# Kernel tuning notes

Measured on AMD Instinct MI355X. Metric: run time of the kernel, lower is better.

The kernel has to match this reference:

```python
"""Hybrid decoder layer: macaron SwiGLU pair around a gated parallel token-mixing block.

One layer computes
  x <- x + 1/2 * SwiGLU_1(RMSNorm(x))
  h  = RMSNorm(x)
  one combined projection h @ w_in -> [stick-breaking q,k,v | dilated q,k,v | memory-attn q | 3 branch gates]
  A: stick-breaking attention (6 heads, strictly causal, no softmax, no positions)
  B: LongNet dilated sliding-window softmax attention (3 groups x 2 heads with (w,d) = (128,1),(512,4),(2048,16)),
     QK-norm + shared T5 relative bias; the groups are combined per position by their softmax denominators
  C: cross-attention into 256 memory tokens (4 heads, QK-norm)
  each branch -> D_MODEL, merged by per-channel sigmoid gates from h, then one output projection
  x <- x + merged @ w_out
  x <- x + 1/2 * SwiGLU_2(RMSNorm(x))
Inputs: x (BATCH, SEQ, D_MODEL), mem (BATCH, 256, D_MODEL), weights. Output: (BATCH, SEQ, D_MODEL).
"""
import math
import jax
import jax.numpy as jnp
from jax import lax
import numpy as np

D_MODEL = 1024
BATCH = 4
SEQ = 8192
DEPTH = 1

HEAD_DIM = 64
N_SB_HEADS = 6
DIL_GROUPS = ((128, 1), (512, 4), (2048, 16))
HG = 2
N_DIL_HEADS = HG * len(DIL_GROUPS)
N_X_HEADS = 4
N_MEM = 256
D_FF = 2816
N_BUCKETS = 32
MAX_DISTANCE = 2048
Q_BLOCK = 128
EPS = 1e-6
N_BRANCH = 3
SB_W = N_SB_HEADS * HEAD_DIM
DIL_W = N_DIL_HEADS * HEAD_DIM
DIL_OUT_W = HG * HEAD_DIM
X_W = N_X_HEADS * HEAD_DIM
IN_COLS = 3 * SB_W + 3 * DIL_W + X_W + N_BRANCH * D_MODEL


def _rmsnorm(x, g):
    xf = x.astype(jnp.float32)
    y = xf * lax.rsqrt(jnp.mean(xf * xf, axis=-1, keepdims=True) + EPS)
    return (y * g.astype(jnp.float32)).astype(x.dtype)


def _swiglu(h, w_gu, w_down):
    a, b = jnp.split(h @ w_gu, 2, axis=-1)
    return (jax.nn.silu(a) * b) @ w_down


def _t5_bucket(dist):
    max_exact = N_BUCKETS // 2
    nf = jnp.maximum(dist, 1).astype(jnp.float32)
    large = max_exact + (jnp.log(nf / max_exact) / math.log(MAX_DISTANCE / max_exact)
                         * (N_BUCKETS - max_exact)).astype(jnp.int32)
    large = jnp.minimum(large, N_BUCKETS - 1)
    return jnp.where(dist < max_exact, dist, large)


def _stick_breaking(q, k, v):
    B, S, H, Dh = q.shape
    scale = 1.0 / math.sqrt(Dh)
    s_pos = jnp.arange(S, dtype=jnp.int32)

    def block(t0):
        qb = lax.dynamic_slice_in_dim(q, t0, Q_BLOCK, axis=1)
        z = jnp.einsum('bqhd,bkhd->bhqk', qb, k).astype(jnp.float32) * scale
        t = t0 + jnp.arange(Q_BLOCK, dtype=jnp.int32)
        causal = (s_pos[None, :] < t[:, None])[None, None]
        log_beta = jax.nn.log_sigmoid(z)
        log_keep = jnp.where(causal, jax.nn.log_sigmoid(-z), 0.0)
        after = lax.cumsum(log_keep, axis=3, reverse=True) - log_keep
        a = jnp.where(causal, jnp.exp(log_beta + after), 0.0)
        return jnp.einsum('bhqk,bkhd->bqhd', a.astype(v.dtype), v)

    starts = jnp.arange(S // Q_BLOCK, dtype=jnp.int32) * Q_BLOCK
    o = lax.map(block, starts)
    return o.transpose(1, 0, 2, 3, 4).reshape(B, S, H * Dh)


def _dilated_attention(q, k, v, rel_bias):
    B, S, _, Dh = q.shape
    qs = [q[:, :, g * HG:(g + 1) * HG] for g in range(len(DIL_GROUPS))]
    ks = [k[:, :, g * HG:(g + 1) * HG] for g in range(len(DIL_GROUPS))]
    vs = [v[:, :, g * HG:(g + 1) * HG] for g in range(len(DIL_GROUPS))]
    dists, biases = [], []
    for g, (w, d) in enumerate(DIL_GROUPS):
        dist = d * jnp.arange(w // d + 1, dtype=jnp.int32)
        dists.append(dist)
        tbl = rel_bias[:, g * HG:(g + 1) * HG].astype(jnp.float32)
        biases.append(tbl[_t5_bucket(dist)].T)

    def block(t0):
        t = t0 + jnp.arange(Q_BLOCK, dtype=jnp.int32)
        outs, lses = [], []
        for g in range(len(DIL_GROUPS)):
            qb = lax.dynamic_slice_in_dim(qs[g], t0, Q_BLOCK, axis=1)
            idx = t[:, None] - dists[g][None, :]
            valid = idx >= 0
            idx = jnp.maximum(idx, 0)
            kg = ks[g][:, idx]
            vg = vs[g][:, idx]
            logits = jnp.einsum('bqhd,bqkhd->bhqk', qb, kg).astype(jnp.float32)
            logits = logits + biases[g][None, :, None, :]
            logits = jnp.where(valid[None, None], logits, -jnp.inf)
            lse = jax.nn.logsumexp(logits, axis=-1)
            p = jnp.exp(logits - lse[..., None])
            outs.append(jnp.einsum('bhqk,bqkhd->bqhd', p.astype(vg.dtype), vg).astype(jnp.float32))
            lses.append(lse)
        wts = jax.nn.softmax(jnp.stack(lses, axis=0), axis=0)
        wts = wts.transpose(0, 1, 3, 2)[..., None]
        o = jnp.sum(wts * jnp.stack(outs, axis=0), axis=0)
        return o.astype(q.dtype).reshape(B, Q_BLOCK, HG * Dh)

    starts = jnp.arange(S // Q_BLOCK, dtype=jnp.int32) * Q_BLOCK
    o = lax.map(block, starts)
    return o.transpose(1, 0, 2, 3).reshape(B, S, HG * Dh)


def _memory_attention(q, mk, mv):
    B, S, H, Dh = q.shape
    logits = jnp.einsum('bshd,bmhd->bhsm', q, mk).astype(jnp.float32)
    p = jax.nn.softmax(logits, axis=-1)
    o = jnp.einsum('bhsm,bmhd->bshd', p.astype(mv.dtype), mv)
    return o.reshape(B, S, H * Dh)


def setup_inputs(seed: int = 0) -> dict:
    key = jax.random.key(seed)
    ks = jax.random.split(key, 24)
    f32 = jnp.float32

    def w(k, shape, fan_in, mult=1.0):
        return jax.random.normal(k, shape, f32) * (mult * fan_in ** -0.5)

    def gain(k, shape):
        return 1.0 + 0.05 * jax.random.normal(k, shape, f32)

    return {
        "x": jax.random.normal(ks[0], (BATCH, SEQ, D_MODEL), f32),
        "mem": jax.random.normal(ks[1], (BATCH, N_MEM, D_MODEL), f32),
        "rel_bias": 0.2 * jax.random.normal(ks[2], (N_BUCKETS, N_DIL_HEADS), f32),
        "ffn1_norm": gain(ks[3], (DEPTH, D_MODEL)),
        "ffn1_w_gu": w(ks[4], (DEPTH, D_MODEL, 2 * D_FF), D_MODEL),
        "ffn1_w_down": w(ks[5], (DEPTH, D_FF, D_MODEL), D_FF),
        "mix_norm": gain(ks[6], (DEPTH, D_MODEL)),
        "mem_norm": gain(ks[7], (DEPTH, D_MODEL)),
        "w_in": w(ks[8], (DEPTH, D_MODEL, IN_COLS), D_MODEL),
        "w_mem_kv": w(ks[9], (DEPTH, D_MODEL, 2 * X_W), D_MODEL),
        "dil_q_gain": gain(ks[10], (DEPTH, HEAD_DIM)),
        "dil_k_gain": gain(ks[11], (DEPTH, HEAD_DIM)),
        "x_q_gain": gain(ks[12], (DEPTH, HEAD_DIM)),
        "x_k_gain": gain(ks[13], (DEPTH, HEAD_DIM)),
        "w_br_sb": w(ks[14], (DEPTH, SB_W, D_MODEL), SB_W),
        "w_br_dil": w(ks[15], (DEPTH, DIL_OUT_W, D_MODEL), DIL_OUT_W),
        "w_br_x": w(ks[16], (DEPTH, X_W, D_MODEL), X_W),
        "w_out": w(ks[17], (DEPTH, D_MODEL, D_MODEL), D_MODEL),
        "ffn2_norm": gain(ks[18], (DEPTH, D_MODEL)),
        "ffn2_w_gu": w(ks[19], (DEPTH, D_MODEL, 2 * D_FF), D_MODEL),
        "ffn2_w_down": w(ks[20], (DEPTH, D_FF, D_MODEL), D_FF),
    }


def reference(x, mem, rel_bias, ffn1_norm, ffn1_w_gu, ffn1_w_down, mix_norm, mem_norm, w_in,
              w_mem_kv, dil_q_gain, dil_k_gain, x_q_gain, x_k_gain, w_br_sb, w_br_dil, w_br_x,
              w_out, ffn2_norm, ffn2_w_gu, ffn2_w_down):
    B, S, D = x.shape
    M = mem.shape[1]
    scale = 1.0 / math.sqrt(HEAD_DIM)
    split_at = [int(i) for i in np.cumsum([SB_W, SB_W, SB_W, DIL_W, DIL_W, DIL_W, X_W])]
    for l in range(DEPTH):
        x = x + 0.5 * _swiglu(_rmsnorm(x, ffn1_norm[l]), ffn1_w_gu[l], ffn1_w_down[l])

        h = _rmsnorm(x, mix_norm[l])
        proj = h @ w_in[l]
        q_sb, k_sb, v_sb, q_d, k_d, v_d, q_x, gates = jnp.split(proj, split_at, axis=-1)

        o_sb = _stick_breaking(q_sb.reshape(B, S, N_SB_HEADS, HEAD_DIM),
                               k_sb.reshape(B, S, N_SB_HEADS, HEAD_DIM),
                               v_sb.reshape(B, S, N_SB_HEADS, HEAD_DIM))

        qd = _rmsnorm(q_d.reshape(B, S, N_DIL_HEADS, HEAD_DIM), dil_q_gain[l]) * scale
        kd = _rmsnorm(k_d.reshape(B, S, N_DIL_HEADS, HEAD_DIM), dil_k_gain[l])
        o_dil = _dilated_attention(qd, kd, v_d.reshape(B, S, N_DIL_HEADS, HEAD_DIM), rel_bias)

        mn = _rmsnorm(mem, mem_norm[l])
        mk, mv = jnp.split(mn @ w_mem_kv[l], 2, axis=-1)
        mk = _rmsnorm(mk.reshape(B, M, N_X_HEADS, HEAD_DIM), x_k_gain[l])
        mv = mv.reshape(B, M, N_X_HEADS, HEAD_DIM)
        qx = _rmsnorm(q_x.reshape(B, S, N_X_HEADS, HEAD_DIM), x_q_gain[l]) * scale
        o_x = _memory_attention(qx, mk, mv)

        g = jax.nn.sigmoid(gates.astype(jnp.float32)).reshape(B, S, N_BRANCH, D).astype(x.dtype)
        merged = (g[:, :, 0] * (o_sb @ w_br_sb[l])
                  + g[:, :, 1] * (o_dil @ w_br_dil[l])
                  + g[:, :, 2] * (o_x @ w_br_x[l]))
        x = x + merged @ w_out[l]

        x = x + 0.5 * _swiglu(_rmsnorm(x, ffn2_norm[l]), ffn2_w_gu[l], ffn2_w_down[l])
    return x
```

## Files before the change

kernel.hip:

```cpp
#include <hip/hip_runtime.h>
#include <cstdint>
#include <cstdio>

constexpr int NB = 4, S = 8192, D = 1024, M = NB * S;
constexpr int FF = 2816, NGU = 2 * FF;
constexpr int HD = 64;
constexpr int NQKV = 2560, NGATE = 3072, INCOLS = NQKV + NGATE;
constexpr int NMEM = 256, MROWS = NB * NMEM;
constexpr int NOC = 768;
constexpr float EPS = 1e-6f;
constexpr float LOG2E = 1.4426950408889634f;
constexpr float QSCALE = 0.125f * LOG2E;

typedef unsigned short bf16_t;
__device__ __forceinline__ float bf2f(bf16_t v) { return __uint_as_float(((unsigned)v) << 16); }
__device__ __forceinline__ bf16_t f2bf(float f) { unsigned u = __float_as_uint(f); return (bf16_t)((u + 0x7fffu + ((u >> 16) & 1u)) >> 16); }

constexpr size_t MiB = 1u << 20;
constexpr size_t WS_CTL = 0, CTL_ZERO_BYTES = 1 * MiB;
constexpr size_t WS_SS1 = 256 * 1024, WS_SS2 = 384 * 1024, WS_RSTD0 = 512 * 1024, WS_BIAS = 768 * 1024;
constexpr size_t WS_WGU1 = 2 * MiB, WS_WD1 = 13 * MiB, WS_WIN = 19 * MiB, WS_WGU2 = 30 * MiB, WS_WD2 = 41 * MiB, WS_WOUT = 47 * MiB, WS_WSB = 49 * MiB, WS_WDIL = 50 * MiB, WS_WX = 51 * MiB;
constexpr size_t WS_MK = 54 * MiB, WS_MVT = 55 * MiB;
constexpr size_t WS_XB = 64 * MiB;
constexpr size_t WS_BIG = 128 * MiB;
constexpr size_t WS_G = 288 * MiB;
constexpr size_t WS_END = 480 * MiB;
static_assert(WS_WGU1 + (size_t)NGU * D * 2 <= WS_WD1 && WS_WD1 + (size_t)D * FF * 2 <= WS_WIN && WS_WIN + (size_t)INCOLS * D * 2 <= WS_WGU2 && WS_WGU2 + (size_t)NGU * D * 2 <= WS_WD2 &&
              WS_WD2 + (size_t)D * FF * 2 <= WS_WOUT && WS_WOUT + (size_t)D * D * 2 <= WS_WSB && WS_XB + (size_t)M * D * 2 <= WS_BIG && WS_BIG + (size_t)M * NQKV * 2 <= WS_G && WS_G + (size_t)M * NGATE * 2 <= WS_END, "d_ws map");

__device__ const unsigned char T5B[3][129] = {
 {0,1,2,3,4,5,6,7,8,9,10,11,12,13,14,15,16,16,16,16,16,16,17,17,17,17,17,17,17,17,18,18,18,18,18,18,18,18,18,18,19,19,19,19,19,19,19,19,19,19,19,19,19,19,20,20,20,20,20,20,20,20,20,20,20,20,20,20,20,20,20,20,20,21,21,21,21,21,21,21,21,21,21,21,21,21,21,21,21,21,21,21,21,21,21,21,21,21,21,22,22,22,22,22,22,22,22,22,22,22,22,22,22,22,22,22,22,22,22,22,22,22,22,22,22,22,22,22,22},
 {0,4,8,12,16,16,17,17,18,18,19,19,19,19,20,20,20,20,20,21,21,21,21,21,21,22,22,22,22,22,22,22,22,22,23,23,23,23,23,23,23,23,23,23,23,23,24,24,24,24,24,24,24,24,24,24,24,24,24,24,24,24,25,25,25,25,25,25,25,25,25,25,25,25,25,25,25,25,25,25,25,25,25,26,26,26,26,26,26,26,26,26,26,26,26,26,26,26,26,26,26,26,26,26,26,26,26,26,26,26,26,26,26,27,27,27,27,27,27,27,27,27,27,27,27,27,27,27,27},
 {0,16,18,19,20,21,21,22,22,23,23,23,24,24,24,24,25,25,25,25,25,26,26,26,26,26,26,26,26,27,27,27,27,27,27,27,27,27,27,28,28,28,28,28,28,28,28,28,28,28,28,28,29,29,29,29,29,29,29,29,29,29,29,29,29,29,29,29,29,29,30,30,30,30,30,30,30,30,30,30,30,30,30,30,30,30,30,30,30,30,30,30,30,30,30,31,31,31,31,31,31,31,31,31,31,31,31,31,31,31,31,31,31,31,31,31,31,31,31,31,31,31,31,31,31,31,31,31,31}};

struct Ptrs {
    const float *x, *mem, *rel_bias, *ffn1_norm, *ffn1_w_gu, *ffn1_w_down, *mix_norm, *mem_norm, *w_in, *w_mem_kv,
                *dil_q_gain, *dil_k_gain, *x_q_gain, *x_k_gain, *w_br_sb, *w_br_dil, *w_br_x, *w_out, *ffn2_norm, *ffn2_w_gu, *ffn2_w_down;
    float* out; unsigned char* ws;
};

namespace nv {
__global__ void __launch_bounds__(256) rowprep(const float* x, bf16_t* XB, float* RSTD) {
    const int row = blockIdx.x * 4 + (threadIdx.x >> 6), lane = threadIdx.x & 63;
    const float* xr = x + (size_t)row * D; float s = 0.f;
    for (int c = lane; c < D; c += 64) { const float v = xr[c]; s += v * v; XB[(size_t)row * D + c] = f2bf(v); }
    for (int o = 1; o < 64; o <<= 1) s += __shfl_xor(s, o);
    if (lane == 0) RSTD[row] = 1.0f / sqrtf(s * (1.0f / D) + EPS);
}
__global__ void bias_tab(const float* rel_bias, float* BIAS) {
    const int i = threadIdx.x; if (i >= 129) return;
    for (int g = 0; g < 3; ++g) for (int hh = 0; hh < 2; ++hh) BIAS[(g * 2 + hh) * 129 + i] = rel_bias[T5B[g][i] * 6 + g * 2 + hh] * LOG2E;
}
__device__ __forceinline__ void tile_mm(float (&acc)[4][4], const bf16_t* A, int lda, const float* W, int ldw, int wcol, const float* gain, int K, int row0, float* sA, float* sB) {
    const int tid = threadIdx.x, ty = tid >> 4, tx = tid & 15;
    for (int k0 = 0; k0 < K; k0 += 16) {
        { const int r = tid >> 2, kk = (tid & 3) * 4; const bf16_t* ap = A + (size_t)(row0 + r) * lda + k0 + kk;
          for (int i = 0; i < 4; ++i) sA[(kk + i) * 65 + r] = bf2f(ap[i]); }
        { const int k = tid >> 4, n = (tid & 15) * 4; const float g = gain ? gain[k0 + k] : 1.0f; const float* wp = W + (size_t)(k0 + k) * ldw + wcol + n;
          for (int j = 0; j < 4; ++j) sB[k * 64 + n + j] = wp[j] * g; }
        __syncthreads();
#pragma unroll
        for (int k = 0; k < 16; ++k) { float a[4], b[4];
#pragma unroll
            for (int i = 0; i < 4; ++i) a[i] = sA[k * 65 + ty * 4 + i];
#pragma unroll
            for (int j = 0; j < 4; ++j) b[j] = sB[k * 64 + tx * 4 + j];
#pragma unroll
            for (int i = 0; i < 4; ++i)
#pragma unroll
                for (int j = 0; j < 4; ++j) acc[i][j] += a[i] * b[j]; }
        __syncthreads();
    }
}
#define NV_TILE_DECL __shared__ float sA[16 * 65]; __shared__ float sB[16 * 64]; const int tid = threadIdx.x, ty = tid >> 4, tx = tid & 15; const int row0 = blockIdx.y * 64, col0 = blockIdx.x * 64;
#define NV_ZERO(a) for (int i = 0; i < 4; ++i) for (int j = 0; j < 4; ++j) a[i][j] = 0.f;

__global__ void __launch_bounds__(256) ffn_up(const bf16_t* A, const float* W, const float* gain, const float* RSTD, const float* SS, bf16_t* H) {
    NV_TILE_DECL; float a[4][4], b[4][4]; NV_ZERO(a); NV_ZERO(b);
    tile_mm(a, A, D, W, NGU, col0, gain, D, row0, sA, sB);
    tile_mm(b, A, D, W, NGU, FF + col0, gain, D, row0, sA, sB);
    for (int i = 0; i < 4; ++i) { const int row = row0 + ty * 4 + i; const float r = RSTD ? RSTD[row] : 1.0f / sqrtf(SS[row] * (1.0f / D) + EPS);
        for (int j = 0; j < 4; ++j) { const float av = a[i][j] * r, bv = b[i][j] * r; const float h = av / (1.0f + __expf(-av)) * bv; H[(size_t)row * FF + col0 + tx * 4 + j] = f2bf(h); } }
}
__global__ void __launch_bounds__(256) gemm_res(const bf16_t* A, int lda, int K, const float* W, const float* res, float alpha, float* out, bf16_t* XB, float* SS) {
    NV_TILE_DECL; float a[4][4]; NV_ZERO(a);
    tile_mm(a, A, lda, W, D, col0, nullptr, K, row0, sA, sB);
    for (int i = 0; i < 4; ++i) { const int row = row0 + ty * 4 + i; float s = 0.f;
        for (int j = 0; j < 4; ++j) { const size_t o = (size_t)row * D + col0 + tx * 4 + j; const float v = res[o] + alpha * a[i][j]; out[o] = v; if (XB) XB[o] = f2bf(v); s += v * v; }
        if (SS) { s += __shfl_xor(s, 1); s += __shfl_xor(s, 2); s += __shfl_xor(s, 4); s += __shfl_xor(s, 8); if (tx == 0) atomicAdd(SS + row, s); } }
}
__global__ void __launch_bounds__(256) win(const bf16_t* A, const float* W, const float* gain, const float* SS, const float* gq, const float* gk, const float* gxq, bf16_t* QKV, bf16_t* G) {
    NV_TILE_DECL; float a[4][4]; NV_ZERO(a);
    tile_mm(a, A, D, W, INCOLS, col0, gain, D, row0, sA, sB);
    const int head = col0 / 64;
    for (int i = 0; i < 4; ++i) { const int row = row0 + ty * 4 + i; const float r = 1.0f / sqrtf(SS[row] * (1.0f / D) + EPS); float s = 0.f;
        for (int j = 0; j < 4; ++j) { a[i][j] *= r; s += a[i][j] * a[i][j]; }
        s += __shfl_xor(s, 1); s += __shfl_xor(s, 2); s += __shfl_xor(s, 4); s += __shfl_xor(s, 8);
        const float hr = 1.0f / sqrtf(s * (1.0f / HD) + EPS);
        for (int j = 0; j < 4; ++j) { const int d = tx * 4 + j; float v = a[i][j];
            if (head >= 40) { G[(size_t)row * NGATE + (col0 - NQKV) + d] = f2bf(1.0f / (1.0f + __expf(-v))); continue; }
            if (head < 6) v *= QSCALE;
            else if (head >= 18 && head < 24) v = v * hr * gq[d] * QSCALE;
            else if (head >= 24 && head < 30) v = v * hr * gk[d];
            else if (head >= 36) v = v * hr * gxq[d] * QSCALE;
            QKV[(size_t)row * NQKV + col0 + d] = f2bf(v); } }
}
__global__ void __launch_bounds__(512) memkv(const float* mem, const float* gmem, const float* W, const float* gxk, bf16_t* MK, bf16_t* MVT) {
    __shared__ float sx[D]; __shared__ float red[8];
    const int row = blockIdx.x, tid = threadIdx.x, lane = tid & 63, w = tid >> 6; float s = 0.f;
    for (int c = tid; c < D; c += 512) { const float v = mem[(size_t)row * D + c]; s += v * v; sx[c] = v * gmem[c]; }
    for (int o = 1; o < 64; o <<= 1) s += __shfl_xor(s, o);
    if (lane == 0) red[w] = s; __syncthreads();
    float tot = 0.f; for (int i = 0; i < 8; ++i) tot += red[i];
    const float r = 1.0f / sqrtf(tot * (1.0f / D) + EPS);
    float acc = 0.f; for (int k = 0; k < D; ++k) acc += sx[k] * W[(size_t)k * 512 + tid];
    acc *= r;
    const int b = row / NMEM, m = row % NMEM, head = w & 3, d = lane;
    if (w < 4) { float q = acc * acc; for (int o = 1; o < 64; o <<= 1) q += __shfl_xor(q, o);
        MK[(size_t)row * 256 + head * 64 + d] = f2bf(acc / sqrtf(q * (1.0f / HD) + EPS) * gxk[d]); }
    else MVT[((size_t)(b * 4 + head) * 64 + d) * NMEM + m] = f2bf(acc);
}
__device__ __forceinline__ void load_row64(float (&v)[64], const bf16_t* p) {
    const uint4* p4 = (const uint4*)p;
#pragma unroll
    for (int i = 0; i < 8; ++i) { const uint4 u = p4[i]; const unsigned w[4] = {u.x, u.y, u.z, u.w};
#pragma unroll
        for (int j = 0; j < 4; ++j) { v[i * 8 + j * 2] = __uint_as_float(w[j] << 16); v[i * 8 + j * 2 + 1] = __uint_as_float(w[j] & 0xffff0000u); } }
}
__global__ void __launch_bounds__(64) sb_attn(const bf16_t* QKV, bf16_t* OC) {
    const int t = blockIdx.x * 64 + threadIdx.x, h = blockIdx.y, b = blockIdx.z;
    float q[64], o[64]; load_row64(q, QKV + (size_t)(b * S + t) * NQKV + h * 64);
#pragma unroll
    for (int d = 0; d < 64; ++d) o[d] = 0.f;
    float after = 0.f;
    for (int s = blockIdx.x * 64 + 62; s >= 0; --s) {
        const bf16_t* kp = QKV + (size_t)(b * S + s) * NQKV + 384 + h * 64; const bf16_t* vp = kp + 384;
        float kv[64]; load_row64(kv, kp); float z = 0.f;
#pragma unroll
        for (int d = 0; d < 64; ++d) z += q[d] * kv[d];
        const float e = exp2f(-fabsf(z)), l2 = log2f(1.0f + e), sp = fmaxf(z, 0.f) + l2, lb = z - sp;
        const bool on = s < t; const float a = on ? exp2f(lb + after) : 0.f; if (on) after -= sp;
        load_row64(kv, vp);
#pragma unroll
        for (int d = 0; d < 64; ++d) o[d] += a * kv[d];
    }
    bf16_t* op = OC + (size_t)(b * S + t) * NOC + h * 64;
#pragma unroll
    for (int d = 0; d < 64; ++d) op[d] = f2bf(o[d]);
}
__global__ void __launch_bounds__(64) dil_attn(const bf16_t* QKV, const float* BIAS, bf16_t* OC) {
    const int t = blockIdx.x * 64 + threadIdx.x, hh = blockIdx.y, b = blockIdx.z;
    float o[64];
#pragma unroll
    for (int d = 0; d < 64; ++d) o[d] = 0.f;
    float mx = -1e30f, Z = 0.f;
    for (int g = 0; g < 3; ++g) { const int dl = g == 0 ? 1 : (g == 1 ? 4 : 16); const int head = g * 2 + hh;
        float q[64]; load_row64(q, QKV + (size_t)(b * S + t) * NQKV + 1152 + head * 64);
        for (int i = 0; i <= 128; ++i) { const int pos = t - dl * i; if (pos < 0) break;
            const bf16_t* kp = QKV + (size_t)(b * S + pos) * NQKV + 1536 + head * 64; float kv[64]; load_row64(kv, kp); float z = 0.f;
#pragma unroll
            for (int d = 0; d < 64; ++d) z += q[d] * kv[d];
            z += BIAS[(g * 2 + hh) * 129 + i];
            const float mn = fmaxf(mx, z), al = exp2f(mx - mn), p = exp2f(z - mn); mx = mn; Z = Z * al + p;
            load_row64(kv, kp + 384);
#pragma unroll
            for (int d = 0; d < 64; ++d) o[d] = o[d] * al + p * kv[d]; } }
    const float rz = 1.0f / Z; bf16_t* op = OC + (size_t)(b * S + t) * NOC + 384 + hh * 64;
#pragma unroll
    for (int d = 0; d < 64; ++d) op[d] = f2bf(o[d] * rz);
}
__global__ void __launch_bounds__(64) mem_attn(const bf16_t* QKV, const bf16_t* MK, const bf16_t* MVT, bf16_t* OC) {
    const int t = blockIdx.x * 64 + threadIdx.x, head = blockIdx.y, b = blockIdx.z;
    float q[64], o[64]; load_row64(q, QKV + (size_t)(b * S + t) * NQKV + 2304 + head * 64);
#pragma unroll
    for (int d = 0; d < 64; ++d) o[d] = 0.f;
    float mx = -1e30f, Z = 0.f;
    for (int m = 0; m < NMEM; ++m) { float kv[64]; load_row64(kv, MK + (size_t)(b * NMEM + m) * 256 + head * 64); float z = 0.f;
#pragma unroll
        for (int d = 0; d < 64; ++d) z += q[d] * kv[d];
        const float mn = fmaxf(mx, z), al = exp2f(mx - mn), p = exp2f(z - mn); mx = mn; Z = Z * al + p;
#pragma unroll
        for (int d = 0; d < 64; ++d) o[d] = o[d] * al + p * bf2f(MVT[((size_t)(b * 4 + head) * 64 + d) * NMEM + m]); }
    const float rz = 1.0f / Z; bf16_t* op = OC + (size_t)(b * S + t) * NOC + 512 + head * 64;
#pragma unroll
    for (int d = 0; d < 64; ++d) op[d] = f2bf(o[d] * rz);
}
__global__ void __launch_bounds__(256) merge(const bf16_t* OC, const float* Wsb, const float* Wdil, const float* Wx, bf16_t* G) {
    NV_TILE_DECL; float a0[4][4], a1[4][4], a2[4][4]; NV_ZERO(a0); NV_ZERO(a1); NV_ZERO(a2);
    tile_mm(a0, OC, NOC, Wsb, D, col0, nullptr, 384, row0, sA, sB);
    tile_mm(a1, OC + 384, NOC, Wdil, D, col0, nullptr, 128, row0, sA, sB);
    tile_mm(a2, OC + 512, NOC, Wx, D, col0, nullptr, 256, row0, sA, sB);
    for (int i = 0; i < 4; ++i) { const int row = row0 + ty * 4 + i;
        for (int j = 0; j < 4; ++j) { bf16_t* gp = G + (size_t)row * NGATE + col0 + tx * 4 + j;
            const float v = bf2f(gp[0]) * a0[i][j] + bf2f(gp[D]) * a1[i][j] + bf2f(gp[2 * D]) * a2[i][j]; gp[0] = f2bf(v); } }
}
}

namespace pg8 {
#define PG8_LAS __attribute__((address_space(3)))
typedef short bf16x8 __attribute__((ext_vector_type(8)));
typedef float f32x4 __attribute__((ext_vector_type(4)));
typedef float f32x2 __attribute__((ext_vector_type(2)));
typedef unsigned u32x4 __attribute__((ext_vector_type(4)));
typedef unsigned u32x2 __attribute__((ext_vector_type(2)));
constexpr int BM = 256, BK = 64, HALF = 128, HTB = HALF * BK * 2  , STAGE_BYTES = 8 * HTB, NXCD = 8, WGM = 8;

__host__ __device__ __forceinline__ int lds_byte(int r, int c) { const int st = (r >> 4) * 2 + (c >> 5), rr = r & 15, cc = c & 31, ob = rr * 64 + cc * 2; return st * 1024 + (ob ^ (((ob >> 9) & 1) << 5)); }
__host__ __device__ __forceinline__ void stage_rc(int b, int& R, int& C) { const int st = b / 1024, sb = b % 1024, swz = sb ^ (((sb >> 9) & 1) << 5); R = (st >> 1) * 16 + swz / 64; C = (st & 1) * 32 + (swz % 64) / 2; }
__host__ __device__ __forceinline__ int perm32(int rho) { const int n = rho >> 4, i = rho & 15; return 8 * (i >> 2) + 4 * n + (i & 3); }

struct Unit { int pm, pn; };
struct Gemm { const bf16_t* A; const bf16_t* Bt; int M, N, K, lda; };

struct StaticOrder {
    int nM, nN, nwg, G, c;
    __host__ __device__ void init(int M_, int N_, int G_, int c_) { nM = M_ / BM; nN = N_ / BM; nwg = nM * nN; G = G_; c = c_; }
    __host__ __device__ bool next(int i, Unit& u) const {
        const long L = (long)i * G + c; if (L >= nwg) return false;
        int wgid = (int)L; { const int q = nwg / NXCD, r = nwg % NXCD, xcd = wgid % NXCD, off = wgid / NXCD; wgid = (xcd < r ? xcd * (q + 1) : r * (q + 1) + (xcd - r) * q) + off; }
        const int nig = WGM * nN, gid = wgid / nig, fm = gid * WGM, gsz = (nM - fm) < WGM ? (nM - fm) : WGM;
        u.pm = fm + ((wgid % nig) % gsz); u.pn = (wgid % nig) / gsz; return true;
    }
};

typedef float f32x2_t __attribute__((ext_vector_type(2))); typedef __bf16 bf16x2_t __attribute__((ext_vector_type(2)));
__device__ __forceinline__ unsigned cvt_pk_bf16(float lo, float hi) { const f32x2_t v = {lo, hi}; return __builtin_bit_cast(unsigned, __builtin_convertvector(v, bf16x2_t)); }
__device__ __forceinline__ float fast_sigmoid(float v) { return __builtin_amdgcn_rcpf(1.0f + __builtin_amdgcn_exp2f(-LOG2E * v)); }
__device__ __forceinline__ float row_rstd(const float* rstd, const float* ss, int row) { return rstd ? rstd[row] : 1.0f / sqrtf(ss[row] * (1.0f / D) + EPS); }

struct EpiFfnUp {
    static constexpr bool PERM = true;
    bf16_t* H; const float* rstd; const float* ss;
    __device__ __forceinline__ void operator()(const f32x4 (&acc)[2][2][4][2], const Unit& u, int wr, int wc, int fr, int fq) const {
        const int row0 = u.pm * BM + wr * 64 + fr, col0 = u.pn * 128 + wc * 32 + 8 * fq;
#pragma unroll
        for (int ai = 0; ai < 2; ++ai)
#pragma unroll
            for (int m = 0; m < 4; ++m) { const int row = row0 + ai * HALF + m * 16; const float r = row_rstd(rstd, ss, row); float h[8];
#pragma unroll
                for (int n = 0; n < 2; ++n)
#pragma unroll
                    for (int i = 0; i < 4; ++i) { const float a = acc[ai][0][m][n][i] * r, b = acc[ai][1][m][n][i] * r; h[n * 4 + i] = a * fast_sigmoid(a) * b; }
                u32x4 w; w.x = cvt_pk_bf16(h[0], h[1]); w.y = cvt_pk_bf16(h[2], h[3]); w.z = cvt_pk_bf16(h[4], h[5]); w.w = cvt_pk_bf16(h[6], h[7]);
                *(u32x4*)(H + (size_t)row * FF + col0) = w; }
    }
};
struct EpiRes {
    static constexpr bool PERM = false;
    const float* res; float* out; bf16_t* xb; float* ss; float alpha;
    __device__ __forceinline__ void operator()(const f32x4 (&acc)[2][2][4][2], const Unit& u, int wr, int wc, int fr, int fq) const {
        const int row0 = u.pm * BM + wr * 64 + fr, col0 = u.pn * BM + wc * 32 + 4 * fq;
#pragma unroll
        for (int ai = 0; ai < 2; ++ai)
#pragma unroll
            for (int m = 0; m < 4; ++m) { const int row = row0 + ai * HALF + m * 16; const size_t off = (size_t)row * D + col0; float s = 0.f; f32x4 rv[2][2];
#pragma unroll
                for (int bj = 0; bj < 2; ++bj)
#pragma unroll
                    for (int n = 0; n < 2; ++n) rv[bj][n] = *(const f32x4*)(res + off + bj * HALF + n * 16);
#pragma unroll
                for (int bj = 0; bj < 2; ++bj)
#pragma unroll
                    for (int n = 0; n < 2; ++n) { const f32x4 o = rv[bj][n] + acc[ai][bj][m][n] * alpha; *(f32x4*)(out + off + bj * HALF + n * 16) = o;
                        s += (o[0] * o[0] + o[1] * o[1]) + (o[2] * o[2] + o[3] * o[3]);
                        if (xb) { u32x2 w; w.x = cvt_pk_bf16(o[0], o[1]); w.y = cvt_pk_bf16(o[2], o[3]); *(u32x2*)(xb + off + bj * HALF + n * 16) = w; } }
                if (ss) { s += __shfl_xor(s, 16); s += __shfl_xor(s, 32); if (fq == 0) atomicAdd(ss + row, s); }
                asm volatile("" ::: "memory"); }
    }
};
struct EpiWin {
    static constexpr bool PERM = true;
    bf16_t* QKV; bf16_t* G; const float* ss1; const float *gq, *gk, *gxq;
    __device__ __forceinline__ void operator()(const f32x4 (&acc)[2][2][4][2], const Unit& u, int wr, int wc, int fr, int fq) const {
        const int row0 = u.pm * BM + wr * 64 + fr;
        if (u.pn >= 10) {
            const int col0 = (u.pn - 10) * BM + wc * 32 + 8 * fq;
#pragma unroll
            for (int ai = 0; ai < 2; ++ai)
#pragma unroll
                for (int m = 0; m < 4; ++m) { const int row = row0 + ai * HALF + m * 16; const float r = row_rstd(nullptr, ss1, row);
#pragma unroll
                    for (int bj = 0; bj < 2; ++bj) { const f32x4 v0 = acc[ai][bj][m][0] * r, v1 = acc[ai][bj][m][1] * r; u32x4 w;
                        w.x = cvt_pk_bf16(fast_sigmoid(v0[0]), fast_sigmoid(v0[1])); w.y = cvt_pk_bf16(fast_sigmoid(v0[2]), fast_sigmoid(v0[3]));
                        w.z = cvt_pk_bf16(fast_sigmoid(v1[0]), fast_sigmoid(v1[1])); w.w = cvt_pk_bf16(fast_sigmoid(v1[2]), fast_sigmoid(v1[3]));
                        *(u32x4*)(G + (size_t)row * NGATE + col0 + bj * HALF) = w; } }
            return;
        }
        const int head = 4 * u.pn + wc;
        const bool norm = (head >= 18 && head < 30) || head >= 36;
        const float* gain = (head >= 18 && head < 24) ? gq : (head >= 24 && head < 30) ? gk : (head >= 36) ? gxq : nullptr;
        const float cs = (head < 6 || (head >= 18 && head < 24) || head >= 36) ? QSCALE : 1.0f;
        f32x4 mul[2][2];
#pragma unroll
        for (int bj = 0; bj < 2; ++bj)
#pragma unroll
            for (int n = 0; n < 2; ++n) { f32x4 g = {1.f, 1.f, 1.f, 1.f}; if (gain) g = *(const f32x4*)(gain + 32 * bj + 8 * fq + 4 * n); mul[bj][n] = g * cs; }
#pragma unroll
        for (int ai = 0; ai < 2; ++ai)
#pragma unroll
            for (int m = 0; m < 4; ++m) { const int row = row0 + ai * HALF + m * 16; const float r = row_rstd(nullptr, ss1, row); f32x4 v[2][2]; float s = 0.f;
#pragma unroll
                for (int bj = 0; bj < 2; ++bj)
#pragma unroll
                    for (int n = 0; n < 2; ++n) { v[bj][n] = acc[ai][bj][m][n] * r; const f32x4 t = v[bj][n]; s += (t[0] * t[0] + t[1] * t[1]) + (t[2] * t[2] + t[3] * t[3]); }
                float hr = 1.0f;
                if (norm) { s += __shfl_xor(s, 16); s += __shfl_xor(s, 32); hr = 1.0f / sqrtf(s * (1.0f / HD) + EPS); }
#pragma unroll
                for (int bj = 0; bj < 2; ++bj) { const f32x4 v0 = v[bj][0] * mul[bj][0] * hr, v1 = v[bj][1] * mul[bj][1] * hr; u32x4 w;
                    w.x = cvt_pk_bf16(v0[0], v0[1]); w.y = cvt_pk_bf16(v0[2], v0[3]); w.z = cvt_pk_bf16(v1[0], v1[1]); w.w = cvt_pk_bf16(v1[2], v1[3]);
                    *(u32x4*)(QKV + (size_t)row * NQKV + head * 64 + bj * 32 + 8 * fq) = w; } }
    }
};
template <int STEP> struct EpiBranch {
    static constexpr bool PERM = false;
    bf16_t* G; float* macc;
    __device__ __forceinline__ void operator()(const f32x4 (&acc)[2][2][4][2], const Unit& u, int wr, int wc, int fr, int fq) const {
        const int row0 = u.pm * BM + wr * 64 + fr, col0 = u.pn * BM + wc * 32 + 4 * fq;
#pragma unroll
        for (int ai = 0; ai < 2; ++ai)
#pragma unroll
            for (int m = 0; m < 4; ++m) { const int row = row0 + ai * HALF + m * 16;
#pragma unroll
                for (int bj = 0; bj < 2; ++bj)
#pragma unroll
                    for (int n = 0; n < 2; ++n) { const int col = col0 + bj * HALF + n * 16; bf16_t* gp = G + (size_t)row * NGATE + col; float* mp = macc + (size_t)row * D + col;
                        const u32x2 gw = *(const u32x2*)(gp + STEP * D);
                        const f32x4 g = {__uint_as_float(gw.x << 16), __uint_as_float(gw.x & 0xffff0000u), __uint_as_float(gw.y << 16), __uint_as_float(gw.y & 0xffff0000u)};
                        f32x4 v = g * acc[ai][bj][m][n];
                        if (STEP > 0) v += *(const f32x4*)mp;
                        if (STEP < 2) *(f32x4*)mp = v;
                        else { u32x2 w; w.x = cvt_pk_bf16(v[0], v[1]); w.y = cvt_pk_bf16(v[2], v[3]); *(u32x2*)gp = w; } }
                asm volatile("" ::: "memory"); }
    }
};

template <class Epi, class Sched>
__device__ __forceinline__ void gemm_phase(PG8_LAS unsigned char* lds, const Gemm g, const Sched& S, const Epi& E, const int wid  ) {
    int lane; asm volatile("v_mbcnt_lo_u32_b32 %0, -1, 0\n\tv_mbcnt_hi_u32_b32 %0, -1, %0" : "=v"(lane));
    const int tid = wid * 64 + lane, wr = wid >> 2, wc = wid & 3, fr = lane & 15, fq = lane >> 4;
    const int K = g.K, nt = K / BK, lda = g.lda;
    unsigned voffA[2], voffB[2];
#pragma unroll
    for (int i = 0; i < 2; ++i) { int R, C; stage_rc(tid * 16 + i * 8192, R, C); const int Rb = Epi::PERM ? ((R & ~31) + perm32(R & 31)) : R;
        voffA[i] = (unsigned)(R * lda + C) * 2u; voffB[i] = (unsigned)(Rb * K + C) * 2u; }
    const size_t kstep = (size_t)(BK * 2);
    const size_t hsA = (size_t)HALF * lda * 2, hsB = (size_t)HALF * K * 2;
    const size_t tsA = 2 * hsA, tsB = 2 * hsB;
    const unsigned ldsw = (unsigned)wid * 1024u;
    const int aoff = lds_byte(wr * 64 + fr, fq * 8), boff = lds_byte(wc * 32 + fr, fq * 8);
#define PG8_SA(b, h) (((b) * 2 + (h)) * HTB)
#define PG8_SB(b, h) ((4 + (b) * 2 + (h)) * HTB)
#define PG8_STAGE(bufoff, gbase, voff) do { _Pragma("unroll") for (int _i = 0; _i < 2; ++_i) \
        __builtin_amdgcn_global_load_lds((const unsigned*)((const char*)(gbase) + (voff)[_i]), (PG8_LAS unsigned*)(lds + (bufoff) + ldsw + _i * 8192), 16, 0, 0); } while (0)
#define PG8_LDA(dst, b, h) do { _Pragma("unroll") for (int m = 0; m < 4; ++m) _Pragma("unroll") for (int k = 0; k < 2; ++k) dst[m][k] = *(const PG8_LAS bf16x8*)(lds + PG8_SA(b, h) + aoff + m * 2048 + k * 1024); } while (0)
#define PG8_LDB(dst, b, h) do { _Pragma("unroll") for (int n = 0; n < 2; ++n) _Pragma("unroll") for (int k = 0; k < 2; ++k) dst[n][k] = *(const PG8_LAS bf16x8*)(lds + PG8_SB(b, h) + boff + n * 2048 + k * 1024); } while (0)
#define PG8_MMA(ai, bj, At, Bt) do { __builtin_amdgcn_s_setprio(1); _Pragma("unroll") for (int m = 0; m < 4; ++m) _Pragma("unroll") for (int n = 0; n < 2; ++n) _Pragma("unroll") for (int k = 0; k < 2; ++k) \
        acc[ai][bj][m][n] = __builtin_amdgcn_mfma_f32_16x16x32_bf16(Bt[n][k], At[m][k], acc[ai][bj][m][n], 0, 0, 0); __builtin_amdgcn_s_setprio(0); } while (0)
#define PG8_WAIT_V(n) asm volatile("s_waitcnt vmcnt(" #n ")" ::: "memory")
#define PG8_WAIT_L(n) asm volatile("s_waitcnt lgkmcnt(" #n ")" ::: "memory")
#define PG8_BAR __builtin_amdgcn_s_barrier()
#define PG8_SCHED __builtin_amdgcn_sched_barrier(0)
    Unit cur, nxt; int ui = 0;
    if (!S.next(0, cur)) return;
    f32x4 acc[2][2][4][2];
#pragma unroll
    for (int a = 0; a < 2; ++a)
#pragma unroll
        for (int b = 0; b < 2; ++b)
#pragma unroll
            for (int m = 0; m < 4; ++m)
#pragma unroll
                for (int n = 0; n < 2; ++n) acc[a][b][m][n] = (f32x4){0.f, 0.f, 0.f, 0.f};
    bf16x8 At[4][2], B0[2][2], B1[2][2];
    const char* cA = (const char*)g.A + (size_t)cur.pm * tsA; const char* cB = (const char*)g.Bt + (size_t)cur.pn * tsB;
    PG8_STAGE(PG8_SB(0, 0), cB, voffB); PG8_STAGE(PG8_SB(0, 1), cB + hsB, voffB); PG8_STAGE(PG8_SA(0, 0), cA, voffA); PG8_STAGE(PG8_SA(0, 1), cA + hsA, voffA);
    if (wr == 1) PG8_BAR;
    PG8_WAIT_V(2); PG8_BAR;
    PG8_STAGE(PG8_SB(1, 0), cB + kstep, voffB); PG8_STAGE(PG8_SA(1, 0), cA + kstep, voffA); PG8_STAGE(PG8_SB(1, 1), cB + hsB + kstep, voffB);
    PG8_WAIT_V(6); PG8_BAR;
    for (;;) {
        const bool has_next = S.next(ui + 1, nxt);
        const char* nA = has_next ? (const char*)g.A + (size_t)nxt.pm * tsA : cA; const char* nB = has_next ? (const char*)g.Bt + (size_t)nxt.pn * tsB : cB;
        for (int t = 0; t < nt; t += 2) {
            const bool last = (t == nt - 2);
            const char* a1 = cA + (size_t)(t + 1) * kstep;
            const char* a2 = last ? nA : cA + (size_t)(t + 2) * kstep; const char* b2 = last ? nB : cB + (size_t)(t + 2) * kstep;
            const char* a3 = a2 + kstep; const char* b3 = b2 + kstep;
            PG8_LDB(B0, 0, 0); PG8_LDB(B1, 0, 1); PG8_SCHED; PG8_LDA(At, 0, 0); PG8_STAGE(PG8_SA(1, 1), a1 + hsA, voffA);
            PG8_WAIT_V(8); PG8_WAIT_L(0); PG8_BAR; PG8_MMA(0, 0, At, B0); PG8_MMA(0, 1, At, B1); PG8_BAR; PG8_SCHED;
            PG8_LDA(At, 0, 1); PG8_STAGE(PG8_SB(0, 0), b2, voffB); PG8_STAGE(PG8_SB(0, 1), b2 + hsB, voffB); PG8_STAGE(PG8_SA(0, 0), a2, voffA);
            PG8_WAIT_V(8); PG8_WAIT_L(0); PG8_BAR; PG8_MMA(1, 0, At, B0); PG8_MMA(1, 1, At, B1); PG8_BAR; PG8_SCHED;
            PG8_LDB(B0, 1, 0); PG8_LDB(B1, 1, 1); PG8_SCHED; PG8_LDA(At, 1, 0); PG8_STAGE(PG8_SA(0, 1), a2 + hsA, voffA);
            PG8_WAIT_V(8); PG8_WAIT_L(0); PG8_BAR; PG8_MMA(0, 0, At, B0); PG8_MMA(0, 1, At, B1); PG8_BAR; PG8_SCHED;
            PG8_LDA(At, 1, 1); PG8_STAGE(PG8_SB(1, 0), b3, voffB); PG8_STAGE(PG8_SB(1, 1), b3 + hsB, voffB); PG8_STAGE(PG8_SA(1, 0), a3, voffA);
            PG8_WAIT_V(8); PG8_WAIT_L(0); PG8_BAR; PG8_MMA(1, 0, At, B0); PG8_MMA(1, 1, At, B1); PG8_BAR; PG8_SCHED;
        }
        if (wr == 0) PG8_BAR;
        E(acc, cur, wr, wc, fr, fq);
        if (!has_next) break;
#pragma unroll
        for (int a = 0; a < 2; ++a)
#pragma unroll
            for (int b = 0; b < 2; ++b)
#pragma unroll
                for (int m = 0; m < 4; ++m)
#pragma unroll
                    for (int n = 0; n < 2; ++n) acc[a][b][m][n] = (f32x4){0.f, 0.f, 0.f, 0.f};
        cur = nxt; cA = nA; cB = nB; ++ui;
        if (wr == 1) PG8_BAR;
    }
    PG8_WAIT_V(0);
    PG8_BAR;
#undef PG8_SA
#undef PG8_SB
#undef PG8_STAGE
#undef PG8_LDA
#undef PG8_LDB
#undef PG8_MMA
#undef PG8_WAIT_V
#undef PG8_WAIT_L
#undef PG8_BAR
#undef PG8_SCHED
}
}

namespace att {
#define ATT_LAS __attribute__((address_space(3)))
typedef short bf16x8 __attribute__((ext_vector_type(8)));
typedef short s16x4 __attribute__((ext_vector_type(4)));
typedef float f32x16 __attribute__((ext_vector_type(16)));
typedef unsigned u32x2 __attribute__((ext_vector_type(2)));
typedef unsigned u32x4 __attribute__((ext_vector_type(4)));
constexpr int KSTRIDE = 144, KSTAGE = 32 * KSTRIDE;
constexpr int VSTRIDE = 192, VSTAGE = 32 * VSTRIDE;
constexpr int WSTAGE = KSTAGE + VSTAGE;
constexpr int TBLN = 132;
constexpr int LDS_TBL = 0, LDS_VST = 4096, LDS_BYTES = LDS_VST + 8 * WSTAGE;
constexpr float NEG = -1e30f;
__device__ __forceinline__ int crow(int r, int hi) { return (r & 3) + 8 * (r >> 2) + 4 * hi; }
typedef float f32x2_t __attribute__((ext_vector_type(2))); typedef __bf16 bf16x2_t __attribute__((ext_vector_type(2)));
__device__ __forceinline__ unsigned cvtpk(float lo, float hi) { const f32x2_t v = {lo, hi}; return __builtin_bit_cast(unsigned, __builtin_convertvector(v, bf16x2_t)); }

__device__ __forceinline__ void load_frag4(bf16x8 (&f)[4], const bf16_t* rowp, int hi) {
#pragma unroll
    for (int d0 = 0; d0 < 4; ++d0) f[d0] = *(const bf16x8*)(rowp + d0 * 16 + hi * 8);
}
__device__ __forceinline__ f32x16 qk_tile(const bf16x8 (&kf)[4], const bf16x8 (&qf)[4]) {
    f32x16 s = {0.f, 0.f, 0.f, 0.f, 0.f, 0.f, 0.f, 0.f, 0.f, 0.f, 0.f, 0.f, 0.f, 0.f, 0.f, 0.f};
#pragma unroll
    for (int d0 = 0; d0 < 4; ++d0) s = __builtin_amdgcn_mfma_f32_32x32x16_bf16(kf[d0], qf[d0], s, 0, 0, 0);
    return s;
}
struct TileRegs { u32x4 k[4], v[4]; };
template <class KRow, class VRow> __device__ __forceinline__ void load_tile(TileRegs& t, KRow krow, VRow vrow, int lane) {
#pragma unroll
    for (int j = 0; j < 4; ++j) { const int r = 8 * j + (lane >> 3); t.k[j] = *(const u32x4*)(krow(r) + (lane & 7) * 8); t.v[j] = *(const u32x4*)(vrow(r) + (lane & 7) * 8); }
}
__device__ __forceinline__ void stage_tile(ATT_LAS unsigned char* st, const TileRegs& t, int lane) {
#pragma unroll
    for (int j = 0; j < 4; ++j) { const int r = 8 * j + (lane >> 3);
        *(ATT_LAS u32x4*)(st + r * KSTRIDE + (lane & 7) * 16) = t.k[j]; *(ATT_LAS u32x4*)(st + KSTAGE + r * VSTRIDE + (lane & 7) * 16) = t.v[j]; }
}
__device__ __forceinline__ void read_kfrag(bf16x8 (&kf)[4], ATT_LAS const unsigned char* st, int lane) {
    ATT_LAS const unsigned char* p = st + (lane & 31) * KSTRIDE + (lane >> 5) * 16;
#pragma unroll
    for (int d0 = 0; d0 < 4; ++d0) kf[d0] = *(ATT_LAS const bf16x8*)(p + d0 * 32);
}
typedef short v4i16_t __attribute__((ext_vector_type(4)));
__device__ __forceinline__ s16x4 vtr(ATT_LAS const unsigned char* p) { return __builtin_bit_cast(s16x4, __builtin_amdgcn_ds_read_tr16_b64_v4i16((ATT_LAS v4i16_t*)p)); }
__device__ __forceinline__ void pv_lds(f32x16 (&o)[2], ATT_LAS const unsigned char* vb, const bf16x8 (&pw)[2]) {
#pragma unroll
    for (int s = 0; s < 2; ++s)
#pragma unroll
        for (int d0 = 0; d0 < 2; ++d0) { const s16x4 lo = vtr(vb + (16 * s) * VSTRIDE + 64 * d0), hi = vtr(vb + (16 * s + 8) * VSTRIDE + 64 * d0);
            const bf16x8 vf = {lo[0], lo[1], lo[2], lo[3], hi[0], hi[1], hi[2], hi[3]};
            o[d0] = __builtin_amdgcn_mfma_f32_32x32x16_bf16(vf, pw[s], o[d0], 0, 0, 0); }
}
__device__ __forceinline__ void pack_p(bf16x8 (&pw)[2], const f32x16& p) {
#pragma unroll
    for (int s = 0; s < 2; ++s) { u32x4 w; w.x = cvtpk(p[8 * s], p[8 * s + 1]); w.y = cvtpk(p[8 * s + 2], p[8 * s + 3]); w.z = cvtpk(p[8 * s + 4], p[8 * s + 5]); w.w = cvtpk(p[8 * s + 6], p[8 * s + 7]);
        pw[s] = __builtin_bit_cast(bf16x8, w); }
}
__device__ __forceinline__ void softmax_step(f32x16& p, float& m, float& zl, f32x16 (&o)[2]) {
    float tm = fmaxf(fmaxf(p[0], p[1]), fmaxf(p[2], p[3]));
#pragma unroll
    for (int r = 4; r < 16; r += 4) tm = fmaxf(tm, fmaxf(fmaxf(p[r], p[r + 1]), fmaxf(p[r + 2], p[r + 3])));
    tm = fmaxf(tm, __shfl_xor(tm, 32));
    const float mn = fmaxf(m, tm), al = __builtin_amdgcn_exp2f(m - mn); m = mn;
    float s = 0.f;
#pragma unroll
    for (int r = 0; r < 16; ++r) { p[r] = __builtin_amdgcn_exp2f(p[r] - mn); s += p[r]; }
    zl = zl * al + s;
#pragma unroll
    for (int d0 = 0; d0 < 2; ++d0)
#pragma unroll
        for (int r = 0; r < 16; ++r) o[d0][r] *= al;
}
__device__ __forceinline__ void store_o(const f32x16 (&o)[2], float scale, bf16_t* orow, int hi) {
#pragma unroll
    for (int d0 = 0; d0 < 2; ++d0)
#pragma unroll
        for (int g = 0; g < 4; ++g) { u32x2 w; w.x = cvtpk(o[d0][4 * g] * scale, o[d0][4 * g + 1] * scale); w.y = cvtpk(o[d0][4 * g + 2] * scale, o[d0][4 * g + 3] * scale);
            *(u32x2*)(orow + 32 * d0 + 8 * g + 4 * hi) = w; }
}

__device__ __forceinline__ void sb_unit(int id, const bf16_t* QKV, bf16_t* OC, ATT_LAS unsigned char* vst, int lane) {
    const int bh = id >> 8, qt = id & 255, b = bh / 6, h = bh - 6 * b, t0 = qt * 32, i = lane & 31, hi = lane >> 5;
    const bf16_t* base = QKV + (size_t)b * S * NQKV + h * 64;
    bf16x8 qf[4]; load_frag4(qf, base + (size_t)(t0 + i) * NQKV, hi);
    f32x16 o[2];
#pragma unroll
    for (int r = 0; r < 16; ++r) { o[0][r] = 0.f; o[1][r] = 0.f; }
    ATT_LAS const unsigned char* vb = vst + KSTAGE + (4 * hi + ((lane & 15) >> 2)) * VSTRIDE + ((lane >> 4) & 1) * 32 + (lane & 3) * 8;
    float c = 0.f;
    TileRegs tn;
    load_tile(tn, [&](int r) { return base + 384 + (size_t)(t0 + r) * NQKV; }, [&](int r) { return base + 768 + (size_t)(t0 + r) * NQKV; }, lane);
#pragma unroll 1
    for (int k0 = t0; ; k0 -= 32) {
        const TileRegs tc = tn;
        const bool more = k0 >= 32;
        if (more) { const int kn = k0 - 32; load_tile(tn, [&](int r) { return base + 384 + (size_t)(kn + r) * NQKV; }, [&](int r) { return base + 768 + (size_t)(kn + r) * NQKV; }, lane); }
        asm volatile("s_waitcnt lgkmcnt(0)" ::: "memory");
        stage_tile(vst, tc, lane);
        asm volatile("s_waitcnt lgkmcnt(0)" ::: "memory");
        bf16x8 kf[4]; read_kfrag(kf, vst, lane);
        f32x16 z = qk_tile(kf, qf);
        float w[16];
        const bool diag = (k0 == t0);
#pragma unroll
        for (int r = 0; r < 16; ++r) { const float zz = z[r], e = __builtin_amdgcn_exp2f(-fabsf(zz)), l2 = __builtin_amdgcn_logf(1.0f + e);
            float sp = fmaxf(zz, 0.f) + l2, lb = fminf(zz, 0.f) - l2;
            if (diag && !(crow(r, hi) < i)) { sp = 0.f; lb = NEG; }
            w[r] = sp; z[r] = lb; }
        float a[16], T[4], Tp[4];
#pragma unroll
        for (int g = 0; g < 4; ++g) { a[4 * g + 3] = 0.f; a[4 * g + 2] = w[4 * g + 3]; a[4 * g + 1] = a[4 * g + 2] + w[4 * g + 2]; a[4 * g] = a[4 * g + 1] + w[4 * g + 1]; T[g] = a[4 * g] + w[4 * g]; }
#pragma unroll
        for (int g = 0; g < 4; ++g) Tp[g] = __shfl_xor(T[g], 32);
        const float p3 = T[3] + Tp[3], p2 = T[2] + Tp[2], p1 = T[1] + Tp[1], p0 = T[0] + Tp[0];
        float cum[4]; cum[3] = 0.f; cum[2] = p3; cum[1] = p3 + p2; cum[0] = cum[1] + p1; const float total = cum[0] + p0;
        f32x16 p;
#pragma unroll
        for (int g = 0; g < 4; ++g) { const float bg = c - cum[g] - (hi == 0 ? Tp[g] : 0.f);
#pragma unroll
            for (int j = 0; j < 4; ++j) p[4 * g + j] = __builtin_amdgcn_exp2f(z[4 * g + j] + (bg - a[4 * g + j])); }
        c -= total;
        bf16x8 pw[2]; pack_p(pw, p);
        asm volatile("s_waitcnt lgkmcnt(0)" ::: "memory");
        pv_lds(o, vb, pw);
        if (!more || __all(c < -150.0f)) break;
    }
    store_o(o, 1.0f, OC + (size_t)(b * S + t0 + i) * NOC + h * 64, hi);
}

__device__ __forceinline__ void dil_tile(int T, int& g, int& kt) { if (T < 5) { g = 2; kt = T; } else if (T < 13) { g = 1; kt = T - 5; } else { g = 0; kt = T - 13; } }
__device__ __forceinline__ void dil_unit(int id, const bf16_t* QKV, bf16_t* OC, ATT_LAS const float* tbl, ATT_LAS unsigned char* vst, int lane) {
    const int b = id >> 9, hh = (id >> 8) & 1, blk = (id >> 4) & 15, res = id & 15, i = lane & 31, hi = lane >> 5;
    const int tb = 512 * blk + res, tq = tb + 16 * i;
    const bf16_t* base = QKV + (size_t)b * S * NQKV;
    f32x16 o[2];
#pragma unroll
    for (int r = 0; r < 16; ++r) { o[0][r] = 0.f; o[1][r] = 0.f; }
    ATT_LAS const unsigned char* vb = vst + KSTAGE + (4 * hi + ((lane & 15) >> 2)) * VSTRIDE + ((lane >> 4) & 1) * 32 + (lane & 3) * 8;
    float m = NEG, zl = 0.f;
    bf16x8 qf[4]; TileRegs tn;
#define DIL_LOAD(T_) do { int g_, kt_; dil_tile((T_), g_, kt_); const int sh_ = 2 * g_, hd_ = 2 * g_ + hh, rg_ = tb & ((1 << sh_) - 1), Jt_ = (tb >> sh_) - 128 + 32 * kt_, Jm_ = (S >> sh_) - 1; \
        auto krow_ = [&](int r) { int J_ = Jt_ + r; J_ = J_ < 0 ? 0 : J_; J_ = J_ > Jm_ ? Jm_ : J_; return base + (size_t)(rg_ + (J_ << sh_)) * NQKV + 1536 + hd_ * 64; }; \
        load_tile(tn, krow_, [&](int r) { return krow_(r) + 384; }, lane); } while (0)
    DIL_LOAD(0);
    int gprev = -1;
#pragma unroll 1
    for (int T = 0; T < 33; ++T) {
        int g, kt; dil_tile(T, g, kt);
        const int sh = 2 * g, sq = 16 >> sh, Jt0 = (tb >> sh) - 128 + 32 * kt;
        if (g != gprev) { load_frag4(qf, base + (size_t)tq * NQKV + 1152 + (2 * g + hh) * 64, hi); gprev = g; }
        const TileRegs tc = tn;
        if (T + 1 < 33) DIL_LOAD(T + 1);
        if (Jt0 + 31 < 0) continue;
        ATT_LAS const float* tb_g = tbl + (g * 2 + hh) * TBLN + 1;
        asm volatile("s_waitcnt lgkmcnt(0)" ::: "memory");
        stage_tile(vst, tc, lane);
        asm volatile("s_waitcnt lgkmcnt(0)" ::: "memory");
        bf16x8 kf[4]; read_kfrag(kf, vst, lane);
        f32x16 p = qk_tile(kf, qf);
        const int c0 = sq * i + 128 - 32 * kt - 4 * hi;
#pragma unroll
        for (int r = 0; r < 16; ++r) { const int kk = (r & 3) + 8 * (r >> 2); int idx = c0 - kk; idx = idx < -1 ? -1 : idx; idx = idx > 129 ? 129 : idx;
            float bv = tb_g[idx]; if (Jt0 + 4 * hi + kk < 0) bv = NEG; p[r] += bv; }
        softmax_step(p, m, zl, o);
        bf16x8 pw[2]; pack_p(pw, p);
        asm volatile("s_waitcnt lgkmcnt(0)" ::: "memory");
        pv_lds(o, vb, pw);
    }
#undef DIL_LOAD
    const float Z = zl + __shfl_xor(zl, 32);
    store_o(o, 1.0f / Z, OC + (size_t)(b * S + tq) * NOC + 384 + hh * 64, hi);
}

__device__ __forceinline__ void mem_unit(int id, const bf16_t* QKV, const bf16_t* MK, const bf16_t* MV, bf16_t* OC, ATT_LAS unsigned char* vst, int lane) {
    const int b = id >> 10, head = (id >> 8) & 3, qt = id & 255, t0 = qt * 32, i = lane & 31, hi = lane >> 5;
    bf16x8 qf[4]; load_frag4(qf, QKV + (size_t)(b * S + t0 + i) * NQKV + 2304 + head * 64, hi);
    f32x16 o[2];
#pragma unroll
    for (int r = 0; r < 16; ++r) { o[0][r] = 0.f; o[1][r] = 0.f; }
    ATT_LAS const unsigned char* vb = vst + KSTAGE + (4 * hi + ((lane & 15) >> 2)) * VSTRIDE + ((lane >> 4) & 1) * 32 + (lane & 3) * 8;
    float m = NEG, zl = 0.f;
    const bf16_t* kb = MK + (size_t)(b * NMEM) * 256 + head * 64; const bf16_t* vbs = MV + (size_t)(b * NMEM) * 256 + head * 64;
    TileRegs tn;
    load_tile(tn, [&](int r) { return kb + (size_t)r * 256; }, [&](int r) { return vbs + (size_t)r * 256; }, lane);
#pragma unroll 1
    for (int kt = 0; kt < 8; ++kt) {
        const TileRegs tc = tn;
        if (kt + 1 < 8) { const int mn = 32 * (kt + 1); load_tile(tn, [&](int r) { return kb + (size_t)(mn + r) * 256; }, [&](int r) { return vbs + (size_t)(mn + r) * 256; }, lane); }
        asm volatile("s_waitcnt lgkmcnt(0)" ::: "memory");
        stage_tile(vst, tc, lane);
        asm volatile("s_waitcnt lgkmcnt(0)" ::: "memory");
        bf16x8 kf[4]; read_kfrag(kf, vst, lane);
        f32x16 p = qk_tile(kf, qf);
        softmax_step(p, m, zl, o);
        bf16x8 pw[2]; pack_p(pw, p);
        pv_lds(o, vb, pw);
    }
    const float Z = zl + __shfl_xor(zl, 32);
    store_o(o, 1.0f / Z, OC + (size_t)(b * S + t0 + i) * NOC + 512 + head * 64, hi);
}
}

constexpr int RING_OFF = 0, RING_BYTES = 131072;
constexpr int LDSCTL_OFF = RING_BYTES, MISC_OFF = LDSCTL_OFF + 320;
constexpr int LDS_BYTES = 147456;
static_assert(att::LDS_BYTES <= RING_BYTES && pg8::STAGE_BYTES <= RING_BYTES && MISC_OFF + 128 <= LDS_BYTES, "LDS map");
#define GAS __attribute__((address_space(1)))
#define LAS __attribute__((address_space(3)))
typedef unsigned v4u __attribute__((ext_vector_type(4)));
typedef float f32x4 __attribute__((ext_vector_type(4)));
typedef GAS unsigned gu32;
#define LDS_WAIT() asm volatile("s_waitcnt lgkmcnt(0)" ::: "memory")
constexpr int CW_BAR = 4096;
#define XB_TMO      128
#define XB_XCNT(j)  (256  + 64 * (j))
#define XB_XSUB(j)  (1280 + 64 * (j))
#define XB_XGEN(j)  (2304 + 64 * (j))
#define XB_TOP      3328
#define XB_TOPGEN   3392
#define XCD_BAR_WORDS 3456
#define XB_SPIN_CAP (1u << 18)

__device__ __forceinline__ unsigned xb_ld(unsigned* p)              { return __hip_atomic_load(p, __ATOMIC_RELAXED, __HIP_MEMORY_SCOPE_AGENT); }
__device__ __forceinline__ unsigned xb_add(unsigned* p, unsigned v) { return __hip_atomic_fetch_add(p, v, __ATOMIC_RELAXED, __HIP_MEMORY_SCOPE_AGENT); }
__device__ __forceinline__ unsigned xb_xcc_id() { return (unsigned)__builtin_amdgcn_s_getreg((3 << 11) | 20) & 0xFu; }
#define XB_SPIN(cond, bar) do { unsigned _sp = 0; while (cond) { __builtin_amdgcn_s_sleep(1); \
    if ((++_sp & 255u) == 0u) { if (xb_ld(&(bar)[XB_TMO])) break; if (_sp > XB_SPIN_CAP) { atomicAdd(&(bar)[XB_TMO], 1u); break; } } } } while (0)

struct XcdBarrier {
    unsigned* bar; unsigned x;
    volatile LAS unsigned* st;
};

__device__ __forceinline__ XcdBarrier xcd_barrier_post(unsigned* bar, volatile LAS unsigned* st) {
    XcdBarrier b; b.bar = bar; b.x = xb_xcc_id(); b.st = st;
    if (threadIdx.x == 0) (void)xb_add(&bar[XB_XCNT(b.x)], 1u);
    return b;
}
__device__ __forceinline__ void xcd_barrier_complete(unsigned* bar, unsigned x, unsigned& nloc, unsigned& nx) {
    const unsigned G = gridDim.x * gridDim.y * gridDim.z;
    unsigned sum, cnt, mine, sp = 0u;
    for (;;) {
        sum = 0u; cnt = 0u; mine = 0u;
#pragma unroll
        for (unsigned j = 0; j < 16; ++j) { const unsigned c = xb_ld(&bar[XB_XCNT(j)]); sum += c; cnt += (c > 0u) ? 1u : 0u; mine = (j == x) ? c : mine; }
        if (sum == G) break;
        __builtin_amdgcn_s_sleep(1);
        if ((++sp & 255u) == 0u) { if (xb_ld(&bar[XB_TMO])) break; if (sp > XB_SPIN_CAP) { atomicAdd(&bar[XB_TMO], 1u); break; } }
    }
    nloc = mine > 0u ? mine : 1u; nx = cnt > 0u ? cnt : 1u;
}

__device__ __forceinline__ void xcd_barrier(const XcdBarrier& b) {
    asm volatile("s_waitcnt vmcnt(0)" ::: "memory");
    __syncthreads();
    if (threadIdx.x == 0) {
        unsigned* bar = b.bar;
        __builtin_amdgcn_s_waitcnt(0);
        unsigned nloc = b.st[0], nx = b.st[1];
        if (nloc == 0u) { xcd_barrier_complete(bar, b.x, nloc, nx); b.st[0] = nloc; b.st[1] = nx; }
        const unsigned old = xb_add(&bar[XB_XSUB(b.x)], 1u);
        const unsigned gen = old / nloc;
        if (old + 1u == (gen + 1u) * nloc) {
            __builtin_amdgcn_fence(__ATOMIC_RELEASE, "agent");
            asm volatile("s_waitcnt vmcnt(0)" ::: "memory");
            const unsigned og = xb_add(&bar[XB_TOP], 1u);
            const unsigned tg = og / nx;
            if (og + 1u == (tg + 1u) * nx) xb_add(&bar[XB_TOPGEN], 1u);
            else XB_SPIN(xb_ld(&bar[XB_TOPGEN]) == tg, bar);
            __builtin_amdgcn_fence(__ATOMIC_ACQUIRE, "agent");
            xb_add(&bar[XB_XGEN(b.x)], 1u);
            asm volatile("s_waitcnt vmcnt(0)" ::: "memory");
        } else {
            XB_SPIN(xb_ld(&bar[XB_XGEN(b.x)]) == gen, bar);
            __builtin_amdgcn_fence(__ATOMIC_ACQUIRE, "agent");
            asm volatile("s_waitcnt vmcnt(0)" ::: "memory");
        }
    }
    __syncthreads();

}

struct Frame {
    LAS unsigned char* lds;
    volatile LAS unsigned* MISC;
    gu32* ctl;
    int tid, lane, wave, vcu, G;
};

__device__ __forceinline__ unsigned pk2(float lo, float hi) { return (unsigned)f2bf(lo) | ((unsigned)f2bf(hi) << 16); }
__device__ __forceinline__ int dest_row(int kind, int n0) {
    if (kind == 1) return n0 < FF ? (n0 >> 7) * 256 + (n0 & 127) : ((n0 - FF) >> 7) * 256 + 128 + ((n0 - FF) & 127);
    if (kind == 2) return n0 < NQKV ? (n0 & ~255) + (((n0 >> 5) & 1) << 7) + (((n0 >> 6) & 3) << 5) : n0;
    return n0;
}
__device__ __forceinline__ void p0_transpose_item(const float* W, const float* gain, int K, int N, bf16_t* WT, int kind, LAS float* scr, int item, int lane) {
    const int nblk = N / 32, kb = item / nblk, nb = item % nblk, k0 = 64 * kb, n0 = 32 * nb;
#pragma unroll
    for (int i = 0; i < 32; ++i) { const int kk = 2 * i + (lane >> 5); const float g = gain ? gain[k0 + kk] : 1.0f; scr[kk * 33 + (lane & 31)] = W[(size_t)(k0 + kk) * N + n0 + (lane & 31)] * g; }
    LDS_WAIT(); asm volatile("" ::: "memory");
    const int c = lane & 7, r0 = dest_row(kind, n0);
#pragma unroll
    for (int j = 0; j < 4; ++j) { const int n = (lane >> 3) + 8 * j; const LAS float* s = scr + (8 * c) * 33 + n;
        v4u o; o.x = pk2(s[0 * 33], s[1 * 33]); o.y = pk2(s[2 * 33], s[3 * 33]); o.z = pk2(s[4 * 33], s[5 * 33]); o.w = pk2(s[6 * 33], s[7 * 33]);
        *(GAS v4u*)(WT + (size_t)(r0 + n) * K + k0 + 8 * c) = o; }
    LDS_WAIT(); asm volatile("" ::: "memory");
}
__device__ __forceinline__ float wave_sum(float v) {
#pragma unroll
    for (int o = 1; o < 64; o <<= 1) v += __shfl_xor(v, o);
    return v;
}
__device__ __forceinline__ void p0_row(const float* xrow, bf16_t* orow, float* rstd, int lane) {
    const GAS f32x4* xr = (const GAS f32x4*)xrow + lane;
    f32x4 v[4]; float s = 0.f;
#pragma unroll
    for (int j = 0; j < 4; ++j) { v[j] = xr[64 * j]; s += (v[j].x * v[j].x + v[j].y * v[j].y) + (v[j].z * v[j].z + v[j].w * v[j].w); }
    s = wave_sum(s);
    GAS unsigned long long* o8 = (GAS unsigned long long*)orow + lane;
#pragma unroll
    for (int j = 0; j < 4; ++j) o8[64 * j] = (unsigned long long)pk2(v[j].x, v[j].y) | ((unsigned long long)pk2(v[j].z, v[j].w) << 32);
    if (lane == 0) *rstd = 1.0f / sqrtf(s * (1.0f / D) + EPS);
}
#ifndef P0_REP_T
#define P0_REP_T 0
#endif
#ifndef P0_REP_R
#define P0_REP_R 0
#endif
struct WItem { const float* W; const float* gain; bf16_t* WT; int K, N, kind; };
__device__ __forceinline__ void p0_prologue(Frame& F, const Ptrs& P) {
    unsigned char* ws = P.ws;
    for (int u = F.vcu; u < 256; u += F.G) {
        const int rg = u >> 3, hd = u & 7, head = hd & 3, r0 = rg * 32, kb = 128 * F.wave;
        LAS float* sx = (LAS float*)(F.lds + F.wave * 16384);
        LAS float* part = (LAS float*)(F.lds + F.wave * 16384);
        const f32x4 gn = ((const GAS f32x4*)(P.mem_norm + kb))[F.lane & 31];
        float sq[16];
#pragma unroll
        for (int j = 0; j < 16; ++j) { const int r = 2 * j + (F.lane >> 5); const f32x4 v = ((const GAS f32x4*)(P.mem + (size_t)(r0 + r) * D + kb))[F.lane & 31];
            sq[j] = (v.x * v.x + v.y * v.y) + (v.z * v.z + v.w * v.w); *(LAS f32x4*)(sx + r * 128 + 4 * (F.lane & 31)) = v * gn; }
#pragma unroll
        for (int j = 0; j < 16; ++j) { float s = sq[j]; s += __shfl_xor(s, 1); s += __shfl_xor(s, 2); s += __shfl_xor(s, 4); s += __shfl_xor(s, 8); s += __shfl_xor(s, 16); sq[j] = s; }
        LDS_WAIT(); asm volatile("" ::: "memory");
        float av[32];
#pragma unroll
        for (int r = 0; r < 32; ++r) av[r] = 0.f;
        const float* wp = P.w_mem_kv + (size_t)kb * 512 + hd * 64 + F.lane;
#pragma unroll 4
        for (int k = 0; k < 128; k += 4) { float w[4];
#pragma unroll
            for (int i = 0; i < 4; ++i) w[i] = wp[(size_t)(k + i) * 512];
#pragma unroll
            for (int r = 0; r < 32; ++r) { const f32x4 a = *(const LAS f32x4*)(sx + r * 128 + k); av[r] += (a.x * w[0] + a.y * w[1]) + (a.z * w[2] + a.w * w[3]); } }
        LDS_WAIT(); asm volatile("" ::: "memory");
#pragma unroll
        for (int r = 0; r < 32; ++r) part[r * 64 + F.lane] = av[r];
#pragma unroll
        for (int j = 0; j < 16; ++j) if ((F.lane & 31) == 0) part[2048 + 2 * j + (F.lane >> 5)] = sq[j];
        __syncthreads();
        float fv[4], rs[4];
#pragma unroll
        for (int r = 0; r < 4; ++r) { const int row = 4 * F.wave + r; float s = 0.f, q = 0.f;
#pragma unroll
            for (int w8 = 0; w8 < 8; ++w8) { const LAS float* pp = (const LAS float*)(F.lds + w8 * 16384); s += pp[row * 64 + F.lane]; q += pp[2048 + row]; }
            rs[r] = 1.0f / sqrtf(q * (1.0f / D) + EPS); fv[r] = s * rs[r]; }
        const int row0 = r0 + 4 * F.wave, b = row0 / NMEM, mi = row0 % NMEM;
        if (hd < 4) {
#pragma unroll
            for (int r = 0; r < 4; ++r) { const float q = wave_sum(fv[r] * fv[r]); ((bf16_t*)(ws + WS_MK))[(size_t)(row0 + r) * 256 + head * 64 + F.lane] = f2bf(fv[r] / sqrtf(q * (1.0f / HD) + EPS) * P.x_k_gain[F.lane]); }
        } else {
#pragma unroll
            for (int r = 0; r < 4; ++r) ((bf16_t*)(ws + WS_MVT))[(size_t)(row0 + r) * 256 + head * 64 + F.lane] = f2bf(fv[r]);
        }
        __syncthreads();
    }
    if (F.vcu == 0 && F.tid < 129) { float* BIAS = (float*)(ws + WS_BIAS);
        for (int g = 0; g < 3; ++g) for (int hh = 0; hh < 2; ++hh) BIAS[(g * 2 + hh) * 129 + F.tid] = P.rel_bias[T5B[g][F.tid] * 6 + g * 2 + hh] * LOG2E; }
    LAS float* scr = (LAS float*)(F.lds + F.wave * 16384);
    const int gw = F.vcu * 8 + F.wave, NGW = F.G * 8;
    const WItem items[9] = {
        {P.ffn1_w_gu, P.ffn1_norm, (bf16_t*)(ws + WS_WGU1), D, NGU, 1}, {P.w_in, P.mix_norm, (bf16_t*)(ws + WS_WIN), D, INCOLS, 2}, {P.ffn2_w_gu, P.ffn2_norm, (bf16_t*)(ws + WS_WGU2), D, NGU, 1},
        {P.ffn1_w_down, nullptr, (bf16_t*)(ws + WS_WD1), FF, D, 0}, {P.ffn2_w_down, nullptr, (bf16_t*)(ws + WS_WD2), FF, D, 0}, {P.w_out, nullptr, (bf16_t*)(ws + WS_WOUT), D, D, 0},
        {P.w_br_sb, nullptr, (bf16_t*)(ws + WS_WSB), 384, D, 0}, {P.w_br_dil, nullptr, (bf16_t*)(ws + WS_WDIL), 128, D, 0}, {P.w_br_x, nullptr, (bf16_t*)(ws + WS_WX), 256, D, 0}};
    for (int rpt_ = 0; rpt_ <= P0_REP_T; ++rpt_) {
    int itbase = 0;
#pragma unroll
    for (int w = 0; w < 9; ++w) { const int n_it = (items[w].K / 64) * (items[w].N / 32);
        int first = (gw - itbase % NGW + NGW) % NGW;
        for (int it = first; it < n_it; it += NGW) p0_transpose_item(items[w].W, items[w].gain, items[w].K, items[w].N, items[w].WT, items[w].kind, scr, it, F.lane);
        itbase += n_it; } }
    for (int rpr_ = 0; rpr_ <= P0_REP_R; ++rpr_)
    for (int m = gw; m < M; m += 2 * NGW) { const int m2 = m + NGW;
        const GAS f32x4* x0 = (const GAS f32x4*)(P.x + (size_t)m * D) + F.lane; const GAS f32x4* x1 = (const GAS f32x4*)(P.x + (size_t)(m2 < M ? m2 : m) * D) + F.lane;
        f32x4 v0[4], v1[4]; float s0 = 0.f, s1 = 0.f;
#pragma unroll
        for (int j = 0; j < 4; ++j) { v0[j] = x0[64 * j]; v1[j] = x1[64 * j]; }
#pragma unroll
        for (int j = 0; j < 4; ++j) { s0 += (v0[j].x * v0[j].x + v0[j].y * v0[j].y) + (v0[j].z * v0[j].z + v0[j].w * v0[j].w); s1 += (v1[j].x * v1[j].x + v1[j].y * v1[j].y) + (v1[j].z * v1[j].z + v1[j].w * v1[j].w); }
        s0 = wave_sum(s0); s1 = wave_sum(s1);
        GAS unsigned long long* o0 = (GAS unsigned long long*)((bf16_t*)(ws + WS_XB) + (size_t)m * D) + F.lane;
#pragma unroll
        for (int j = 0; j < 4; ++j) o0[64 * j] = (unsigned long long)pk2(v0[j].x, v0[j].y) | ((unsigned long long)pk2(v0[j].z, v0[j].w) << 32);
        if (F.lane == 0) ((float*)(ws + WS_RSTD0))[m] = 1.0f / sqrtf(s0 * (1.0f / D) + EPS);
        if (m2 < M) { GAS unsigned long long* o1 = (GAS unsigned long long*)((bf16_t*)(ws + WS_XB) + (size_t)m2 * D) + F.lane;
#pragma unroll
            for (int j = 0; j < 4; ++j) o1[64 * j] = (unsigned long long)pk2(v1[j].x, v1[j].y) | ((unsigned long long)pk2(v1[j].z, v1[j].w) << 32);
            if (F.lane == 0) ((float*)(ws + WS_RSTD0))[m2] = 1.0f / sqrtf(s1 * (1.0f / D) + EPS); } }
}

#ifndef REP_MASK
#define REP_MASK 0x0
#endif
constexpr int NPHASE = 9;
struct Args { Ptrs P; int ph_lo, ph_hi, use_bar, rep; };
__global__ void __launch_bounds__(512, 2) mega_fwd(Args args) {
    extern __shared__ __attribute__((aligned(16))) unsigned char lds[];
    Frame F;
    F.lds = (LAS unsigned char*)lds;
    F.MISC = (volatile LAS unsigned*)(F.lds + MISC_OFF);
    F.tid = threadIdx.x; F.lane = F.tid & 63; F.wave = __builtin_amdgcn_readfirstlane(F.tid >> 6);
    F.G = gridDim.x; { const int bx = blockIdx.x; F.vcu = (F.G % 8 == 0) ? (bx % 8) * (F.G / 8) + bx / 8 : bx; }
    const Ptrs& P = args.P;
    unsigned char* ws = P.ws;
    F.ctl = (gu32*)(ws + WS_CTL);
    for (int u = F.tid; u < (LDS_BYTES - LDSCTL_OFF) / 4; u += 512) ((LAS unsigned*)(F.lds + LDSCTL_OFF))[u] = 0u;
    __syncthreads();
    XcdBarrier bar; bar.bar = (unsigned*)(F.ctl + CW_BAR); bar.x = 0; bar.st = nullptr;
    if (args.use_bar) bar = xcd_barrier_post((unsigned*)(F.ctl + CW_BAR), F.MISC + 8);
    const int lo = args.ph_lo, hi = args.ph_hi;
#define IN(k) (lo <= (k) && (k) < hi)
#define SEAM(k) do { if (IN(k) && IN((k) + 1)) xcd_barrier(bar); } while (0)
    bf16_t *XB = (bf16_t*)(ws + WS_XB), *OC = XB, *H = (bf16_t*)(ws + WS_BIG), *QKV = H, *G = (bf16_t*)(ws + WS_G);
    float *MACC = (float*)(ws + WS_BIG), *SS1 = (float*)(ws + WS_SS1), *SS2 = (float*)(ws + WS_SS2), *RSTD0 = (float*)(ws + WS_RSTD0);
    const int cblk = (int)blockIdx.x;

    _Pragma("unroll") for (int rp_ = 0; rp_ <= ((REP_MASK >> 0) & 1); ++rp_) if (IN(0)) { if (rp_) xcd_barrier(bar); p0_prologue(F, P); } SEAM(0);
    _Pragma("unroll") for (int rp_ = 0; rp_ <= ((REP_MASK >> 1) & 1); ++rp_) if (IN(1)) { if (rp_) xcd_barrier(bar); pg8::Gemm g{XB, (const bf16_t*)(ws + WS_WGU1), M, NGU, D, D}; pg8::StaticOrder So; So.init(M, NGU, F.G, cblk);
        pg8::EpiFfnUp E{H, RSTD0, nullptr}; pg8::gemm_phase(F.lds, g, So, E, F.wave); } SEAM(1);
    _Pragma("unroll") for (int rp_ = 0; rp_ <= ((REP_MASK >> 2) & 1); ++rp_) if (IN(2)) { if (rp_) xcd_barrier(bar); pg8::Gemm g{H, (const bf16_t*)(ws + WS_WD1), M, D, FF, FF}; pg8::StaticOrder So; So.init(M, D, F.G, cblk);
        pg8::EpiRes E{P.x, P.out, XB, SS1, 0.5f}; pg8::gemm_phase(F.lds, g, So, E, F.wave); } SEAM(2);
    _Pragma("unroll") for (int rp_ = 0; rp_ <= ((REP_MASK >> 3) & 1); ++rp_) if (IN(3)) { if (rp_) xcd_barrier(bar); pg8::Gemm g{XB, (const bf16_t*)(ws + WS_WIN), M, INCOLS, D, D}; pg8::StaticOrder So; So.init(M, INCOLS, F.G, cblk);
        pg8::EpiWin E{QKV, G, SS1, P.dil_q_gain, P.dil_k_gain, P.x_q_gain}; pg8::gemm_phase(F.lds, g, So, E, F.wave); } SEAM(3);
    _Pragma("unroll") for (int rp_ = 0; rp_ <= ((REP_MASK >> 4) & 1); ++rp_) if (IN(4)) { if (rp_) xcd_barrier(bar);
        LAS float* tbl = (LAS float*)(F.lds + att::LDS_TBL); const float* BIAS = (const float*)(ws + WS_BIAS);
        for (int e = F.tid; e < 6 * att::TBLN; e += 512) { const int t = e / att::TBLN, s = e % att::TBLN; tbl[e] = (s >= 1 && s <= 129) ? BIAS[t * 129 + s - 1] : att::NEG; }
        __syncthreads();
        LAS unsigned char* vst = F.lds + att::LDS_VST + F.wave * att::WSTAGE;
        const int gw = F.vcu * 8 + F.wave, NGW = F.G * 8;
        for (int id = gw; id < 2048; id += NGW) att::dil_unit(id, QKV, OC, tbl, vst, F.lane);
        for (int id = gw; id < 4096; id += NGW) att::mem_unit(id, QKV, (const bf16_t*)(ws + WS_MK), (const bf16_t*)(ws + WS_MVT), OC, vst, F.lane);
        for (int id = gw; id < 6144; id += NGW) att::sb_unit(id, QKV, OC, vst, F.lane);
        asm volatile("s_waitcnt vmcnt(0) lgkmcnt(0)" ::: "memory"); __syncthreads();
    } SEAM(4);
    _Pragma("unroll") for (int rp_ = 0; rp_ <= ((REP_MASK >> 5) & 1); ++rp_) if (IN(5)) { if (rp_) xcd_barrier(bar); pg8::StaticOrder So; So.init(M, D, F.G, cblk);
        { pg8::Gemm g{OC, (const bf16_t*)(ws + WS_WSB), M, D, 384, NOC}; pg8::EpiBranch<0> E{G, MACC}; pg8::gemm_phase(F.lds, g, So, E, F.wave); }
        { pg8::Gemm g{OC + 384, (const bf16_t*)(ws + WS_WDIL), M, D, 128, NOC}; pg8::EpiBranch<1> E{G, MACC}; pg8::gemm_phase(F.lds, g, So, E, F.wave); }
        { pg8::Gemm g{OC + 512, (const bf16_t*)(ws + WS_WX), M, D, 256, NOC}; pg8::EpiBranch<2> E{G, MACC}; pg8::gemm_phase(F.lds, g, So, E, F.wave); } } SEAM(5);
    _Pragma("unroll") for (int rp_ = 0; rp_ <= ((REP_MASK >> 6) & 1); ++rp_) if (IN(6)) { if (rp_) xcd_barrier(bar); pg8::Gemm g{G, (const bf16_t*)(ws + WS_WOUT), M, D, D, NGATE}; pg8::StaticOrder So; So.init(M, D, F.G, cblk);
        pg8::EpiRes E{P.out, P.out, XB, SS2, 1.0f}; pg8::gemm_phase(F.lds, g, So, E, F.wave); } SEAM(6);
    _Pragma("unroll") for (int rp_ = 0; rp_ <= ((REP_MASK >> 7) & 1); ++rp_) if (IN(7)) { if (rp_) xcd_barrier(bar); pg8::Gemm g{XB, (const bf16_t*)(ws + WS_WGU2), M, NGU, D, D}; pg8::StaticOrder So; So.init(M, NGU, F.G, cblk);
        pg8::EpiFfnUp E{H, nullptr, SS2}; pg8::gemm_phase(F.lds, g, So, E, F.wave); } SEAM(7);
    _Pragma("unroll") for (int rp_ = 0; rp_ <= ((REP_MASK >> 8) & 1); ++rp_) if (IN(8)) { if (rp_) xcd_barrier(bar); pg8::Gemm g{H, (const bf16_t*)(ws + WS_WD2), M, D, FF, FF}; pg8::StaticOrder So; So.init(M, D, F.G, cblk);
        pg8::EpiRes E{P.out, P.out, nullptr, nullptr, 0.5f}; pg8::gemm_phase(F.lds, g, So, E, F.wave); }
#undef IN
#undef SEAM
}

#ifndef MEGA_MASK
#define MEGA_MASK 0x1ff
#endif
#ifndef ONE_LAUNCH
#define ONE_LAUNCH 1
#endif
extern "C" void kernel_launch(void* const* d_in, const int* in_sizes, int n_in, void* d_out, int out_size, void* d_ws, size_t ws_size, hipStream_t stream) {
    static int grid = 0;
    if (grid == 0) {
        if (n_in != 21 || out_size != M * D || ws_size < WS_END) { fprintf(stderr, "kernel_launch: unexpected shapes (n_in %d out %d ws %zu)\n", n_in, out_size, ws_size); grid = -1; return; }
        int dev = 0, cus = 0, per_cu = 0;
        if (hipGetDevice(&dev) != hipSuccess || hipDeviceGetAttribute(&cus, hipDeviceAttributeMultiprocessorCount, dev) != hipSuccess) { grid = -1; return; }
        if (hipFuncSetAttribute((const void*)mega_fwd, hipFuncAttributeMaxDynamicSharedMemorySize, LDS_BYTES) != hipSuccess) { fprintf(stderr, "kernel_launch: hipFuncSetAttribute failed\n"); grid = -1; return; }
        if (hipOccupancyMaxActiveBlocksPerMultiprocessor(&per_cu, (const void*)mega_fwd, 512, LDS_BYTES) != hipSuccess || per_cu < 1) { fprintf(stderr, "kernel_launch: occupancy query says %d blocks per CU\n", per_cu); grid = -1; (void)hipGetLastError(); return; }
        (void)hipGetLastError();
        grid = cus;
    }
    if (grid < 0) return;
    Args a{};
    { const float** pp = (const float**)&a.P; for (int i = 0; i < 21; ++i) pp[i] = (const float*)d_in[i]; }
    a.P.out = (float*)d_out; a.P.ws = (unsigned char*)d_ws;
    unsigned char* ws = a.P.ws; const Ptrs& P = a.P;
    (void)hipMemsetAsync(ws + WS_CTL, 0, CTL_ZERO_BYTES, stream);
    if (ONE_LAUNCH && MEGA_MASK == 0x1ff) { a.ph_lo = 0; a.ph_hi = NPHASE; a.use_bar = 1; hipLaunchKernelGGL(mega_fwd, dim3(grid), dim3(512), LDS_BYTES, stream, a); return; }
    float *SS1 = (float*)(ws + WS_SS1), *SS2 = (float*)(ws + WS_SS2), *RSTD0 = (float*)(ws + WS_RSTD0), *BIAS = (float*)(ws + WS_BIAS);
    bf16_t *MK = (bf16_t*)(ws + WS_MK), *MVT = (bf16_t*)(ws + WS_MVT), *XB = (bf16_t*)(ws + WS_XB), *OC = XB, *H = (bf16_t*)(ws + WS_BIG), *QKV = H, *G = (bf16_t*)(ws + WS_G);
    for (int p = 0; p < NPHASE; ++p) {
        const bool mega = (MEGA_MASK >> p) & 1;
        if (mega || (p == 0 && MEGA_MASK != 0)) { a.ph_lo = p; a.ph_hi = p + 1; a.use_bar = 0; hipLaunchKernelGGL(mega_fwd, dim3(grid), dim3(512), LDS_BYTES, stream, a); }
        if (mega) continue;
        switch (p) {
        case 0: nv::rowprep<<<M / 4, 256, 0, stream>>>(P.x, XB, RSTD0); nv::bias_tab<<<1, 192, 0, stream>>>(P.rel_bias, BIAS); nv::memkv<<<MROWS, 512, 0, stream>>>(P.mem, P.mem_norm, P.w_mem_kv, P.x_k_gain, MK, MVT); break;
        case 1: nv::ffn_up<<<dim3(FF / 64, M / 64), 256, 0, stream>>>(XB, P.ffn1_w_gu, P.ffn1_norm, RSTD0, nullptr, H); break;
        case 2: nv::gemm_res<<<dim3(D / 64, M / 64), 256, 0, stream>>>(H, FF, FF, P.ffn1_w_down, P.x, 0.5f, P.out, XB, SS1); break;
        case 3: nv::win<<<dim3(INCOLS / 64, M / 64), 256, 0, stream>>>(XB, P.w_in, P.mix_norm, SS1, P.dil_q_gain, P.dil_k_gain, P.x_q_gain, QKV, G); break;
        case 4: nv::sb_attn<<<dim3(S / 64, 6, NB), 64, 0, stream>>>(QKV, OC); nv::dil_attn<<<dim3(S / 64, 2, NB), 64, 0, stream>>>(QKV, BIAS, OC); nv::mem_attn<<<dim3(S / 64, 4, NB), 64, 0, stream>>>(QKV, MK, MVT, OC); break;
        case 5: nv::merge<<<dim3(D / 64, M / 64), 256, 0, stream>>>(OC, P.w_br_sb, P.w_br_dil, P.w_br_x, G); break;
        case 6: nv::gemm_res<<<dim3(D / 64, M / 64), 256, 0, stream>>>(G, NGATE, D, P.w_out, P.out, 1.0f, P.out, XB, SS2); break;
        case 7: nv::ffn_up<<<dim3(FF / 64, M / 64), 256, 0, stream>>>(XB, P.ffn2_w_gu, P.ffn2_norm, nullptr, SS2, H); break;
        case 8: nv::gemm_res<<<dim3(D / 64, M / 64), 256, 0, stream>>>(H, FF, FF, P.ffn2_w_down, P.out, 0.5f, P.out, nullptr, nullptr); break;
        }
    }
}
```

Before: 1.997 ms.

## Keep residual in bf16, bf16 merge accumulator, gate-fold merge option, rsq intrinsics

The residual stream between phases is now kept in bf16 (XB) rather than re-read and re-written as fp32 in out, and fp32 is written only in the final down-projection. The branch-merge accumulator is stored in bf16, which halves its traffic, and the attention output buffer is moved into the output allocation. An optional fold path merges the three branch GEMMs into one K=768 GEMM by rescaling the accumulator with gate ratios mid-K. The change also adds rsq intrinsics, restructures the LDS pointer macros, and adds debug dry/twice epilogue flags. The bf16 residual and bf16 accumulator lose precision, and the gate-ratio fold risks numerical issues when gates are tiny.

```diff
diff --git a/kernel.hip b/kernel.hip
--- a/kernel.hip
+++ b/kernel.hip
@@ -19,7 +19,7 @@
 constexpr size_t MiB = 1u << 20;
 constexpr size_t WS_CTL = 0, CTL_ZERO_BYTES = 1 * MiB;
 constexpr size_t WS_SS1 = 256 * 1024, WS_SS2 = 384 * 1024, WS_RSTD0 = 512 * 1024, WS_BIAS = 768 * 1024;
-constexpr size_t WS_WGU1 = 2 * MiB, WS_WD1 = 13 * MiB, WS_WIN = 19 * MiB, WS_WGU2 = 30 * MiB, WS_WD2 = 41 * MiB, WS_WOUT = 47 * MiB, WS_WSB = 49 * MiB, WS_WDIL = 50 * MiB, WS_WX = 51 * MiB;
+constexpr size_t WS_WGU1 = 2 * MiB, WS_WD1 = 13 * MiB, WS_WIN = 19 * MiB, WS_WGU2 = 30 * MiB, WS_WD2 = 41 * MiB, WS_WOUT = 47 * MiB, WS_WSB = 49 * MiB  , WS_WDIL = 51 * MiB, WS_WX = 52 * MiB, WS_WSB2 = 53 * MiB;
 constexpr size_t WS_MK = 54 * MiB, WS_MVT = 55 * MiB;
 constexpr size_t WS_XB = 64 * MiB;
 constexpr size_t WS_BIG = 128 * MiB;
@@ -226,10 +226,10 @@
 typedef float f32x2_t __attribute__((ext_vector_type(2))); typedef __bf16 bf16x2_t __attribute__((ext_vector_type(2)));
 __device__ __forceinline__ unsigned cvt_pk_bf16(float lo, float hi) { const f32x2_t v = {lo, hi}; return __builtin_bit_cast(unsigned, __builtin_convertvector(v, bf16x2_t)); }
 __device__ __forceinline__ float fast_sigmoid(float v) { return __builtin_amdgcn_rcpf(1.0f + __builtin_amdgcn_exp2f(-LOG2E * v)); }
-__device__ __forceinline__ float row_rstd(const float* rstd, const float* ss, int row) { return rstd ? rstd[row] : 1.0f / sqrtf(ss[row] * (1.0f / D) + EPS); }
+__device__ __forceinline__ float row_rstd(const float* rstd, const float* ss, int row) { return rstd ? rstd[row] : __builtin_amdgcn_rsqf(ss[row] * (1.0f / D) + EPS); }
 
 struct EpiFfnUp {
-    static constexpr bool PERM = true;
+    static constexpr bool PERM = true, FOLD = false, EPI_TWICE = false, EPI_DRY = false;
     bf16_t* H; const float* rstd; const float* ss;
     __device__ __forceinline__ void operator()(const f32x4 (&acc)[2][2][4][2], const Unit& u, int wr, int wc, int fr, int fq) const {
         const int row0 = u.pm * BM + wr * 64 + fr, col0 = u.pn * 128 + wc * 32 + 8 * fq;
@@ -245,9 +245,9 @@
                 *(u32x4*)(H + (size_t)row * FF + col0) = w; }
     }
 };
-struct EpiRes {
-    static constexpr bool PERM = false;
-    const float* res; float* out; bf16_t* xb; float* ss; float alpha;
+template <bool RES_BF16, bool OUT_F32, bool OUT_BF16> struct EpiRes {
+    static constexpr bool PERM = false, FOLD = false, EPI_TWICE = false, EPI_DRY = false;
+    const float* resf; const bf16_t* resb; float* out; bf16_t* xb; float* ss; float alpha;
     __device__ __forceinline__ void operator()(const f32x4 (&acc)[2][2][4][2], const Unit& u, int wr, int wc, int fr, int fq) const {
         const int row0 = u.pm * BM + wr * 64 + fr, col0 = u.pn * BM + wc * 32 + 4 * fq;
 #pragma unroll
@@ -257,24 +257,28 @@
 #pragma unroll
                 for (int bj = 0; bj < 2; ++bj)
 #pragma unroll
-                    for (int n = 0; n < 2; ++n) rv[bj][n] = *(const f32x4*)(res + off + bj * HALF + n * 16);
+                    for (int n = 0; n < 2; ++n) {
+                        if (RES_BF16) { const u32x2 w = *(const u32x2*)(resb + off + bj * HALF + n * 16);
+                            rv[bj][n] = (f32x4){__uint_as_float(w.x << 16), __uint_as_float(w.x & 0xffff0000u), __uint_as_float(w.y << 16), __uint_as_float(w.y & 0xffff0000u)}; }
+                        else rv[bj][n] = *(const f32x4*)(resf + off + bj * HALF + n * 16); }
 #pragma unroll
                 for (int bj = 0; bj < 2; ++bj)
 #pragma unroll
-                    for (int n = 0; n < 2; ++n) { const f32x4 o = rv[bj][n] + acc[ai][bj][m][n] * alpha; *(f32x4*)(out + off + bj * HALF + n * 16) = o;
+                    for (int n = 0; n < 2; ++n) { const f32x4 o = rv[bj][n] + acc[ai][bj][m][n] * alpha;
+                        if (OUT_F32) *(f32x4*)(out + off + bj * HALF + n * 16) = o;
                         s += (o[0] * o[0] + o[1] * o[1]) + (o[2] * o[2] + o[3] * o[3]);
-                        if (xb) { u32x2 w; w.x = cvt_pk_bf16(o[0], o[1]); w.y = cvt_pk_bf16(o[2], o[3]); *(u32x2*)(xb + off + bj * HALF + n * 16) = w; } }
+                        if (OUT_BF16) { u32x2 w; w.x = cvt_pk_bf16(o[0], o[1]); w.y = cvt_pk_bf16(o[2], o[3]); *(u32x2*)(xb + off + bj * HALF + n * 16) = w; } }
                 if (ss) { s += __shfl_xor(s, 16); s += __shfl_xor(s, 32); if (fq == 0) atomicAdd(ss + row, s); }
                 asm volatile("" ::: "memory"); }
     }
 };
 struct EpiWin {
-    static constexpr bool PERM = true;
-    bf16_t* QKV; bf16_t* G; const float* ss1; const float *gq, *gk, *gxq;
+    static constexpr bool PERM = true, FOLD = false, EPI_TWICE = false, EPI_DRY = false;
+    bf16_t* QKV; bf16_t* G; const float* ss1; const float *gq, *gk, *gxq; bf16_t* dry; bf16_t* drybase;
     __device__ __forceinline__ void operator()(const f32x4 (&acc)[2][2][4][2], const Unit& u, int wr, int wc, int fr, int fq) const {
         const int row0 = u.pm * BM + wr * 64 + fr;
         if (u.pn >= 10) {
-            const int col0 = (u.pn - 10) * BM + wc * 32 + 8 * fq;
+            const int col0 = (u.pn - 10) * BM + wc * 64 + 8 * fq;
 #pragma unroll
             for (int ai = 0; ai < 2; ++ai)
 #pragma unroll
@@ -283,7 +287,7 @@
                     for (int bj = 0; bj < 2; ++bj) { const f32x4 v0 = acc[ai][bj][m][0] * r, v1 = acc[ai][bj][m][1] * r; u32x4 w;
                         w.x = cvt_pk_bf16(fast_sigmoid(v0[0]), fast_sigmoid(v0[1])); w.y = cvt_pk_bf16(fast_sigmoid(v0[2]), fast_sigmoid(v0[3]));
                         w.z = cvt_pk_bf16(fast_sigmoid(v1[0]), fast_sigmoid(v1[1])); w.w = cvt_pk_bf16(fast_sigmoid(v1[2]), fast_sigmoid(v1[3]));
-                        *(u32x4*)(G + (size_t)row * NGATE + col0 + bj * HALF) = w; } }
+                        *(u32x4*)(dry ? dry + ((fr + 16 * fq) * 8) : G + (size_t)row * NGATE + col0 + bj * 32) = w; } }
             return;
         }
         const int head = 4 * u.pn + wc;
@@ -304,16 +308,17 @@
 #pragma unroll
                     for (int n = 0; n < 2; ++n) { v[bj][n] = acc[ai][bj][m][n] * r; const f32x4 t = v[bj][n]; s += (t[0] * t[0] + t[1] * t[1]) + (t[2] * t[2] + t[3] * t[3]); }
                 float hr = 1.0f;
-                if (norm) { s += __shfl_xor(s, 16); s += __shfl_xor(s, 32); hr = 1.0f / sqrtf(s * (1.0f / HD) + EPS); }
+                if (norm) { s += __shfl_xor(s, 16); s += __shfl_xor(s, 32); hr = __builtin_amdgcn_rsqf(s * (1.0f / HD) + EPS); }
 #pragma unroll
                 for (int bj = 0; bj < 2; ++bj) { const f32x4 v0 = v[bj][0] * mul[bj][0] * hr, v1 = v[bj][1] * mul[bj][1] * hr; u32x4 w;
                     w.x = cvt_pk_bf16(v0[0], v0[1]); w.y = cvt_pk_bf16(v0[2], v0[3]); w.z = cvt_pk_bf16(v1[0], v1[1]); w.w = cvt_pk_bf16(v1[2], v1[3]);
-                    *(u32x4*)(QKV + (size_t)row * NQKV + head * 64 + bj * 32 + 8 * fq) = w; } }
+                    *(u32x4*)(dry ? dry + ((fr + 16 * fq) * 8) : QKV + (size_t)row * NQKV + head * 64 + bj * 32 + 8 * fq) = w; } }
     }
 };
 template <int STEP> struct EpiBranch {
-    static constexpr bool PERM = false;
-    bf16_t* G; float* macc;
+    static constexpr bool PERM = false, FOLD = false, EPI_TWICE = false, EPI_DRY = false;
+    bf16_t* G; bf16_t* macc;
+    static __device__ __forceinline__ f32x4 up4(u32x2 w) { return (f32x4){__uint_as_float(w.x << 16), __uint_as_float(w.x & 0xffff0000u), __uint_as_float(w.y << 16), __uint_as_float(w.y & 0xffff0000u)}; }
     __device__ __forceinline__ void operator()(const f32x4 (&acc)[2][2][4][2], const Unit& u, int wr, int wc, int fr, int fq) const {
         const int row0 = u.pm * BM + wr * 64 + fr, col0 = u.pn * BM + wc * 32 + 4 * fq;
 #pragma unroll
@@ -323,13 +328,51 @@
 #pragma unroll
                 for (int bj = 0; bj < 2; ++bj)
 #pragma unroll
-                    for (int n = 0; n < 2; ++n) { const int col = col0 + bj * HALF + n * 16; bf16_t* gp = G + (size_t)row * NGATE + col; float* mp = macc + (size_t)row * D + col;
-                        const u32x2 gw = *(const u32x2*)(gp + STEP * D);
-                        const f32x4 g = {__uint_as_float(gw.x << 16), __uint_as_float(gw.x & 0xffff0000u), __uint_as_float(gw.y << 16), __uint_as_float(gw.y & 0xffff0000u)};
-                        f32x4 v = g * acc[ai][bj][m][n];
-                        if (STEP > 0) v += *(const f32x4*)mp;
-                        if (STEP < 2) *(f32x4*)mp = v;
-                        else { u32x2 w; w.x = cvt_pk_bf16(v[0], v[1]); w.y = cvt_pk_bf16(v[2], v[3]); *(u32x2*)gp = w; } }
+                    for (int n = 0; n < 2; ++n) { const int col = col0 + bj * HALF + n * 16; bf16_t* gp = G + (size_t)row * NGATE + col; bf16_t* mp = macc + (size_t)row * D + col;
+                        f32x4 v = up4(*(const u32x2*)(gp + STEP * D)) * acc[ai][bj][m][n];
+                        if (STEP > 0) v += up4(*(const u32x2*)mp);
+                        u32x2 w; w.x = cvt_pk_bf16(v[0], v[1]); w.y = cvt_pk_bf16(v[2], v[3]);
+                        if (STEP < 2) *(u32x2*)mp = w; else *(u32x2*)gp = w; }
+                asm volatile("" ::: "memory"); }
+    }
+};
+struct EpiMerge {
+    static constexpr bool PERM = false, FOLD = true, EPI_TWICE = false, EPI_DRY = false;
+    static constexpr int F1 = 6, F2 = 8, NT = 12;
+    bf16_t* G;
+    static __device__ __forceinline__ f32x4 ldg(const bf16_t* p) { const u32x2 w = *(const u32x2*)p;
+        f32x4 g = {__uint_as_float(w.x << 16), __uint_as_float(w.x & 0xffff0000u), __uint_as_float(w.y << 16), __uint_as_float(w.y & 0xffff0000u)};
+#pragma unroll
+        for (int i = 0; i < 4; ++i) g[i] = fmaxf(g[i], 1e-20f);
+        return g; }
+    __device__ __forceinline__ void fold(f32x4 (&acc)[2][2][4][2], const Unit& u, int step, int wr, int wc, int fr, int fq) const {
+        int ln; asm volatile("v_mbcnt_lo_u32_b32 %0, -1, 0\n\tv_mbcnt_hi_u32_b32 %0, -1, %0" : "=v"(ln));
+        const int row0 = u.pm * BM + wr * 64 + (ln & 15), col0 = u.pn * BM + wc * 32 + 4 * (ln >> 4);
+#pragma unroll
+        for (int ai = 0; ai < 2; ++ai)
+#pragma unroll
+            for (int m = 0; m < 4; ++m) { const bf16_t* gp = G + (unsigned)((row0 + ai * HALF + m * 16) * NGATE + col0 + step * D);
+#pragma unroll
+                for (int bj = 0; bj < 2; ++bj)
+#pragma unroll
+                    for (int n = 0; n < 2; ++n) { const f32x4 ga = ldg(gp + bj * HALF + n * 16), gb = ldg(gp + D + bj * HALF + n * 16); f32x4 r;
+#pragma unroll
+                        for (int i = 0; i < 4; ++i) r[i] = ga[i] * __builtin_amdgcn_rcpf(gb[i]);
+                        acc[ai][bj][m][n] *= r; }
+                asm volatile("" ::: "memory"); }
+    }
+    __device__ __forceinline__ void operator()(const f32x4 (&acc)[2][2][4][2], const Unit& u, int wr, int wc, int fr, int fq) const {
+        int ln; asm volatile("v_mbcnt_lo_u32_b32 %0, -1, 0\n\tv_mbcnt_hi_u32_b32 %0, -1, %0" : "=v"(ln));
+        const int row0 = u.pm * BM + wr * 64 + (ln & 15), col0 = u.pn * BM + wc * 32 + 4 * (ln >> 4);
+#pragma unroll
+        for (int ai = 0; ai < 2; ++ai)
+#pragma unroll
+            for (int m = 0; m < 4; ++m) { bf16_t* gp = G + (unsigned)((row0 + ai * HALF + m * 16) * NGATE + col0);
+#pragma unroll
+                for (int bj = 0; bj < 2; ++bj)
+#pragma unroll
+                    for (int n = 0; n < 2; ++n) { const f32x4 v = acc[ai][bj][m][n] * ldg(gp + 2 * D + bj * HALF + n * 16);
+                        u32x2 w; w.x = cvt_pk_bf16(v[0], v[1]); w.y = cvt_pk_bf16(v[2], v[3]); *(u32x2*)(gp + bj * HALF + n * 16) = w; }
                 asm volatile("" ::: "memory"); }
     }
 };
@@ -352,14 +395,30 @@
 #define PG8_SB(b, h) ((4 + (b) * 2 + (h)) * HTB)
 #define PG8_STAGE(bufoff, gbase, voff) do { _Pragma("unroll") for (int _i = 0; _i < 2; ++_i) \
         __builtin_amdgcn_global_load_lds((const unsigned*)((const char*)(gbase) + (voff)[_i]), (PG8_LAS unsigned*)(lds + (bufoff) + ldsw + _i * 8192), 16, 0, 0); } while (0)
-#define PG8_LDA(dst, b, h) do { _Pragma("unroll") for (int m = 0; m < 4; ++m) _Pragma("unroll") for (int k = 0; k < 2; ++k) dst[m][k] = *(const PG8_LAS bf16x8*)(lds + PG8_SA(b, h) + aoff + m * 2048 + k * 1024); } while (0)
-#define PG8_LDB(dst, b, h) do { _Pragma("unroll") for (int n = 0; n < 2; ++n) _Pragma("unroll") for (int k = 0; k < 2; ++k) dst[n][k] = *(const PG8_LAS bf16x8*)(lds + PG8_SB(b, h) + boff + n * 2048 + k * 1024); } while (0)
+    PG8_LAS const unsigned char* ldsA = lds + aoff; PG8_LAS const unsigned char* ldsB = lds + 4 * HTB + boff;
+    asm volatile("" : "+v"(ldsA), "+v"(ldsB));
+#define PG8_LDA(dst, b, h) do { _Pragma("unroll") for (int m = 0; m < 4; ++m) _Pragma("unroll") for (int k = 0; k < 2; ++k) dst[m][k] = *(const PG8_LAS bf16x8*)(ldsA + ((b) * 2 + (h)) * HTB + m * 2048 + k * 1024); } while (0)
+#define PG8_LDB(dst, b, h) do { _Pragma("unroll") for (int n = 0; n < 2; ++n) _Pragma("unroll") for (int k = 0; k < 2; ++k) dst[n][k] = *(const PG8_LAS bf16x8*)(ldsB + ((b) * 2 + (h)) * HTB + n * 2048 + k * 1024); } while (0)
 #define PG8_MMA(ai, bj, At, Bt) do { __builtin_amdgcn_s_setprio(1); _Pragma("unroll") for (int m = 0; m < 4; ++m) _Pragma("unroll") for (int n = 0; n < 2; ++n) _Pragma("unroll") for (int k = 0; k < 2; ++k) \
         acc[ai][bj][m][n] = __builtin_amdgcn_mfma_f32_16x16x32_bf16(Bt[n][k], At[m][k], acc[ai][bj][m][n], 0, 0, 0); __builtin_amdgcn_s_setprio(0); } while (0)
 #define PG8_WAIT_V(n) asm volatile("s_waitcnt vmcnt(" #n ")" ::: "memory")
 #define PG8_WAIT_L(n) asm volatile("s_waitcnt lgkmcnt(" #n ")" ::: "memory")
 #define PG8_BAR __builtin_amdgcn_s_barrier()
 #define PG8_SCHED __builtin_amdgcn_sched_barrier(0)
+#define PG8_KTILE2(t) do { \
+            const bool last = (t == nt - 2); \
+            const char* a1 = cA + (size_t)(t + 1) * kstep; \
+            const char* a2 = last ? nA : cA + (size_t)(t + 2) * kstep; const char* b2 = last ? nB : cB + (size_t)(t + 2) * kstep; \
+            const char* a3 = a2 + kstep; const char* b3 = b2 + kstep; \
+            PG8_LDB(B0, 0, 0); PG8_LDB(B1, 0, 1); PG8_SCHED; PG8_LDA(At, 0, 0); PG8_STAGE(PG8_SA(1, 1), a1 + hsA, voffA); \
+            PG8_WAIT_V(8); PG8_WAIT_L(0); PG8_BAR; PG8_MMA(0, 0, At, B0); PG8_MMA(0, 1, At, B1); PG8_BAR; PG8_SCHED; \
+            PG8_LDA(At, 0, 1); PG8_STAGE(PG8_SB(0, 0), b2, voffB); PG8_STAGE(PG8_SB(0, 1), b2 + hsB, voffB); PG8_STAGE(PG8_SA(0, 0), a2, voffA); \
+            PG8_WAIT_V(8); PG8_WAIT_L(0); PG8_BAR; PG8_MMA(1, 0, At, B0); PG8_MMA(1, 1, At, B1); PG8_BAR; PG8_SCHED; \
+            PG8_LDB(B0, 1, 0); PG8_LDB(B1, 1, 1); PG8_SCHED; PG8_LDA(At, 1, 0); PG8_STAGE(PG8_SA(0, 1), a2 + hsA, voffA); \
+            PG8_WAIT_V(8); PG8_WAIT_L(0); PG8_BAR; PG8_MMA(0, 0, At, B0); PG8_MMA(0, 1, At, B1); PG8_BAR; PG8_SCHED; \
+            PG8_LDA(At, 1, 1); PG8_STAGE(PG8_SB(1, 0), b3, voffB); PG8_STAGE(PG8_SB(1, 1), b3 + hsB, voffB); PG8_STAGE(PG8_SA(1, 0), a3, voffA); \
+            PG8_WAIT_V(8); PG8_WAIT_L(0); PG8_BAR; PG8_MMA(1, 0, At, B0); PG8_MMA(1, 1, At, B1); PG8_BAR; PG8_SCHED; \
+        } while (0)
     Unit cur, nxt; int ui = 0;
     if (!S.next(0, cur)) return;
     f32x4 acc[2][2][4][2];
@@ -381,22 +440,20 @@
     for (;;) {
         const bool has_next = S.next(ui + 1, nxt);
         const char* nA = has_next ? (const char*)g.A + (size_t)nxt.pm * tsA : cA; const char* nB = has_next ? (const char*)g.Bt + (size_t)nxt.pn * tsB : cB;
-        for (int t = 0; t < nt; t += 2) {
-            const bool last = (t == nt - 2);
-            const char* a1 = cA + (size_t)(t + 1) * kstep;
-            const char* a2 = last ? nA : cA + (size_t)(t + 2) * kstep; const char* b2 = last ? nB : cB + (size_t)(t + 2) * kstep;
-            const char* a3 = a2 + kstep; const char* b3 = b2 + kstep;
-            PG8_LDB(B0, 0, 0); PG8_LDB(B1, 0, 1); PG8_SCHED; PG8_LDA(At, 0, 0); PG8_STAGE(PG8_SA(1, 1), a1 + hsA, voffA);
-            PG8_WAIT_V(8); PG8_WAIT_L(0); PG8_BAR; PG8_MMA(0, 0, At, B0); PG8_MMA(0, 1, At, B1); PG8_BAR; PG8_SCHED;
-            PG8_LDA(At, 0, 1); PG8_STAGE(PG8_SB(0, 0), b2, voffB); PG8_STAGE(PG8_SB(0, 1), b2 + hsB, voffB); PG8_STAGE(PG8_SA(0, 0), a2, voffA);
-            PG8_WAIT_V(8); PG8_WAIT_L(0); PG8_BAR; PG8_MMA(1, 0, At, B0); PG8_MMA(1, 1, At, B1); PG8_BAR; PG8_SCHED;
-            PG8_LDB(B0, 1, 0); PG8_LDB(B1, 1, 1); PG8_SCHED; PG8_LDA(At, 1, 0); PG8_STAGE(PG8_SA(0, 1), a2 + hsA, voffA);
-            PG8_WAIT_V(8); PG8_WAIT_L(0); PG8_BAR; PG8_MMA(0, 0, At, B0); PG8_MMA(0, 1, At, B1); PG8_BAR; PG8_SCHED;
-            PG8_LDA(At, 1, 1); PG8_STAGE(PG8_SB(1, 0), b3, voffB); PG8_STAGE(PG8_SB(1, 1), b3 + hsB, voffB); PG8_STAGE(PG8_SA(1, 0), a3, voffA);
-            PG8_WAIT_V(8); PG8_WAIT_L(0); PG8_BAR; PG8_MMA(1, 0, At, B0); PG8_MMA(1, 1, At, B1); PG8_BAR; PG8_SCHED;
+        if constexpr (Epi::FOLD) {
+            static_assert(Epi::NT == 12 && Epi::F1 == 6 && Epi::F2 == 8, "the fold walk below is written out for K = 384 | 128 | 256");
+            PG8_KTILE2(0); PG8_KTILE2(2); PG8_KTILE2(4);
+            PG8_SCHED; E.fold(acc, cur, 0, wr, wc, fr, fq); PG8_SCHED;
+            PG8_KTILE2(6);
+            PG8_SCHED; E.fold(acc, cur, 1, wr, wc, fr, fq); PG8_SCHED;
+            PG8_KTILE2(8); PG8_KTILE2(10);
+        } else {
+            for (int t = 0; t < nt; t += 2) PG8_KTILE2(t);
         }
         if (wr == 0) PG8_BAR;
         E(acc, cur, wr, wc, fr, fq);
+        if constexpr (Epi::EPI_TWICE) { asm volatile("" ::: "memory"); E(acc, cur, wr, wc, fr, fq); }
+        if constexpr (Epi::EPI_DRY) { asm volatile("" ::: "memory"); Epi E2 = E; E2.dry = E.drybase + (size_t)(blockIdx.x * 8 + wid) * 512; E2(acc, cur, wr, wc, fr, fq); }
         if (!has_next) break;
 #pragma unroll
         for (int a = 0; a < 2; ++a)
@@ -421,6 +478,7 @@
 #undef PG8_WAIT_L
 #undef PG8_BAR
 #undef PG8_SCHED
+#undef PG8_KTILE2
 }
 }
 
@@ -653,13 +711,14 @@
     if ((++_sp & 255u) == 0u) { if (xb_ld(&(bar)[XB_TMO])) break; if (_sp > XB_SPIN_CAP) { atomicAdd(&(bar)[XB_TMO], 1u); break; } } } } while (0)
 
 struct XcdBarrier {
-    unsigned* bar; unsigned x;
+    int wave; unsigned* bar; unsigned x;
     volatile LAS unsigned* st;
 };
 
-__device__ __forceinline__ XcdBarrier xcd_barrier_post(unsigned* bar, volatile LAS unsigned* st) {
-    XcdBarrier b; b.bar = bar; b.x = xb_xcc_id(); b.st = st;
-    if (threadIdx.x == 0) (void)xb_add(&bar[XB_XCNT(b.x)], 1u);
+__device__ __forceinline__ bool xb_thread0(int wave) { int ln; asm volatile("v_mbcnt_lo_u32_b32 %0, -1, 0\n\tv_mbcnt_hi_u32_b32 %0, -1, %0" : "=v"(ln)); return ln == 0 && wave == 0; }
+__device__ __forceinline__ XcdBarrier xcd_barrier_post(unsigned* bar, volatile LAS unsigned* st, int wave) {
+    XcdBarrier b; b.wave = wave; b.bar = bar; b.x = xb_xcc_id(); b.st = st;
+    if (xb_thread0(wave)) (void)xb_add(&bar[XB_XCNT(b.x)], 1u);
     return b;
 }
 __device__ __forceinline__ void xcd_barrier_complete(unsigned* bar, unsigned x, unsigned& nloc, unsigned& nx) {
@@ -679,7 +738,7 @@
 __device__ __forceinline__ void xcd_barrier(const XcdBarrier& b) {
     asm volatile("s_waitcnt vmcnt(0)" ::: "memory");
     __syncthreads();
-    if (threadIdx.x == 0) {
+    if (xb_thread0(b.wave)) {
         unsigned* bar = b.bar;
         __builtin_amdgcn_s_waitcnt(0);
         unsigned nloc = b.st[0], nx = b.st[1];
@@ -710,16 +769,17 @@
     LAS unsigned char* lds;
     volatile LAS unsigned* MISC;
     gu32* ctl;
-    int tid, lane, wave, vcu, G;
+    int wave, vcu, G;
 };
+__device__ __forceinline__ int lane_now() { int ln; asm volatile("v_mbcnt_lo_u32_b32 %0, -1, 0\n\tv_mbcnt_hi_u32_b32 %0, -1, %0" : "=v"(ln)); return ln; }
 
 __device__ __forceinline__ unsigned pk2(float lo, float hi) { return (unsigned)f2bf(lo) | ((unsigned)f2bf(hi) << 16); }
 __device__ __forceinline__ int dest_row(int kind, int n0) {
     if (kind == 1) return n0 < FF ? (n0 >> 7) * 256 + (n0 & 127) : ((n0 - FF) >> 7) * 256 + 128 + ((n0 - FF) & 127);
-    if (kind == 2) return n0 < NQKV ? (n0 & ~255) + (((n0 >> 5) & 1) << 7) + (((n0 >> 6) & 3) << 5) : n0;
+    if (kind == 2) return (n0 & ~255) + (((n0 >> 5) & 1) << 7) + (((n0 >> 6) & 3) << 5);
     return n0;
 }
-__device__ __forceinline__ void p0_transpose_item(const float* W, const float* gain, int K, int N, bf16_t* WT, int kind, LAS float* scr, int item, int lane) {
+__device__ __forceinline__ void p0_transpose_item(const float* W, const float* gain, int K, int N, bf16_t* WT, int kind, int ldk, int koff, LAS float* scr, int item, int lane) {
     const int nblk = N / 32, kb = item / nblk, nb = item % nblk, k0 = 64 * kb, n0 = 32 * nb;
 #pragma unroll
     for (int i = 0; i < 32; ++i) { const int kk = 2 * i + (lane >> 5); const float g = gain ? gain[k0 + kk] : 1.0f; scr[kk * 33 + (lane & 31)] = W[(size_t)(k0 + kk) * N + n0 + (lane & 31)] * g; }
@@ -728,7 +788,7 @@
 #pragma unroll
     for (int j = 0; j < 4; ++j) { const int n = (lane >> 3) + 8 * j; const LAS float* s = scr + (8 * c) * 33 + n;
         v4u o; o.x = pk2(s[0 * 33], s[1 * 33]); o.y = pk2(s[2 * 33], s[3 * 33]); o.z = pk2(s[4 * 33], s[5 * 33]); o.w = pk2(s[6 * 33], s[7 * 33]);
-        *(GAS v4u*)(WT + (size_t)(r0 + n) * K + k0 + 8 * c) = o; }
+        *(GAS v4u*)(WT + (size_t)(r0 + n) * ldk + koff + k0 + 8 * c) = o; }
     LDS_WAIT(); asm volatile("" ::: "memory");
 }
 __device__ __forceinline__ float wave_sum(float v) {
@@ -747,31 +807,37 @@
     for (int j = 0; j < 4; ++j) o8[64 * j] = (unsigned long long)pk2(v[j].x, v[j].y) | ((unsigned long long)pk2(v[j].z, v[j].w) << 32);
     if (lane == 0) *rstd = 1.0f / sqrtf(s * (1.0f / D) + EPS);
 }
+#ifndef USE_FOLD
+#define USE_FOLD 0
+#endif
+#ifndef P5_REP
+#define P5_REP 0
+#endif
 #ifndef P0_REP_T
 #define P0_REP_T 0
 #endif
 #ifndef P0_REP_R
 #define P0_REP_R 0
 #endif
-struct WItem { const float* W; const float* gain; bf16_t* WT; int K, N, kind; };
+struct WItem { const float* W; const float* gain; bf16_t* WT; int K, N, kind, ldk, koff; };
 __device__ __forceinline__ void p0_prologue(Frame& F, const Ptrs& P) {
-    unsigned char* ws = P.ws;
+    unsigned char* ws = P.ws; const int lane_ = lane_now(), tid_ = F.wave * 64 + lane_;
     for (int u = F.vcu; u < 256; u += F.G) {
         const int rg = u >> 3, hd = u & 7, head = hd & 3, r0 = rg * 32, kb = 128 * F.wave;
         LAS float* sx = (LAS float*)(F.lds + F.wave * 16384);
         LAS float* part = (LAS float*)(F.lds + F.wave * 16384);
-        const f32x4 gn = ((const GAS f32x4*)(P.mem_norm + kb))[F.lane & 31];
+        const f32x4 gn = ((const GAS f32x4*)(P.mem_norm + kb))[lane_ & 31];
         float sq[16];
 #pragma unroll
-        for (int j = 0; j < 16; ++j) { const int r = 2 * j + (F.lane >> 5); const f32x4 v = ((const GAS f32x4*)(P.mem + (size_t)(r0 + r) * D + kb))[F.lane & 31];
-            sq[j] = (v.x * v.x + v.y * v.y) + (v.z * v.z + v.w * v.w); *(LAS f32x4*)(sx + r * 128 + 4 * (F.lane & 31)) = v * gn; }
+        for (int j = 0; j < 16; ++j) { const int r = 2 * j + (lane_ >> 5); const f32x4 v = ((const GAS f32x4*)(P.mem + (size_t)(r0 + r) * D + kb))[lane_ & 31];
+            sq[j] = (v.x * v.x + v.y * v.y) + (v.z * v.z + v.w * v.w); *(LAS f32x4*)(sx + r * 128 + 4 * (lane_ & 31)) = v * gn; }
 #pragma unroll
         for (int j = 0; j < 16; ++j) { float s = sq[j]; s += __shfl_xor(s, 1); s += __shfl_xor(s, 2); s += __shfl_xor(s, 4); s += __shfl_xor(s, 8); s += __shfl_xor(s, 16); sq[j] = s; }
         LDS_WAIT(); asm volatile("" ::: "memory");
         float av[32];
 #pragma unroll
         for (int r = 0; r < 32; ++r) av[r] = 0.f;
-        const float* wp = P.w_mem_kv + (size_t)kb * 512 + hd * 64 + F.lane;
+        const float* wp = P.w_mem_kv + (size_t)kb * 512 + hd * 64 + lane_;
 #pragma unroll 4
         for (int k = 0; k < 128; k += 4) { float w[4];
 #pragma unroll
@@ -780,58 +846,62 @@
             for (int r = 0; r < 32; ++r) { const f32x4 a = *(const LAS f32x4*)(sx + r * 128 + k); av[r] += (a.x * w[0] + a.y * w[1]) + (a.z * w[2] + a.w * w[3]); } }
         LDS_WAIT(); asm volatile("" ::: "memory");
 #pragma unroll
-        for (int r = 0; r < 32; ++r) part[r * 64 + F.lane] = av[r];
-#pragma unroll
-        for (int j = 0; j < 16; ++j) if ((F.lane & 31) == 0) part[2048 + 2 * j + (F.lane >> 5)] = sq[j];
+        for (int r = 0; r < 32; ++r) part[r * 64 + lane_] = av[r];
+#pragma unroll
+        for (int j = 0; j < 16; ++j) if ((lane_ & 31) == 0) part[2048 + 2 * j + (lane_ >> 5)] = sq[j];
         __syncthreads();
         float fv[4], rs[4];
 #pragma unroll
         for (int r = 0; r < 4; ++r) { const int row = 4 * F.wave + r; float s = 0.f, q = 0.f;
 #pragma unroll
-            for (int w8 = 0; w8 < 8; ++w8) { const LAS float* pp = (const LAS float*)(F.lds + w8 * 16384); s += pp[row * 64 + F.lane]; q += pp[2048 + row]; }
+            for (int w8 = 0; w8 < 8; ++w8) { const LAS float* pp = (const LAS float*)(F.lds + w8 * 16384); s += pp[row * 64 + lane_]; q += pp[2048 + row]; }
             rs[r] = 1.0f / sqrtf(q * (1.0f / D) + EPS); fv[r] = s * rs[r]; }
         const int row0 = r0 + 4 * F.wave, b = row0 / NMEM, mi = row0 % NMEM;
         if (hd < 4) {
 #pragma unroll
-            for (int r = 0; r < 4; ++r) { const float q = wave_sum(fv[r] * fv[r]); ((bf16_t*)(ws + WS_MK))[(size_t)(row0 + r) * 256 + head * 64 + F.lane] = f2bf(fv[r] / sqrtf(q * (1.0f / HD) + EPS) * P.x_k_gain[F.lane]); }
+            for (int r = 0; r < 4; ++r) { const float q = wave_sum(fv[r] * fv[r]); ((bf16_t*)(ws + WS_MK))[(size_t)(row0 + r) * 256 + head * 64 + lane_] = f2bf(fv[r] / sqrtf(q * (1.0f / HD) + EPS) * P.x_k_gain[lane_]); }
         } else {
 #pragma unroll
-            for (int r = 0; r < 4; ++r) ((bf16_t*)(ws + WS_MVT))[(size_t)(row0 + r) * 256 + head * 64 + F.lane] = f2bf(fv[r]);
+            for (int r = 0; r < 4; ++r) ((bf16_t*)(ws + WS_MVT))[(size_t)(row0 + r) * 256 + head * 64 + lane_] = f2bf(fv[r]);
         }
         __syncthreads();
     }
-    if (F.vcu == 0 && F.tid < 129) { float* BIAS = (float*)(ws + WS_BIAS);
-        for (int g = 0; g < 3; ++g) for (int hh = 0; hh < 2; ++hh) BIAS[(g * 2 + hh) * 129 + F.tid] = P.rel_bias[T5B[g][F.tid] * 6 + g * 2 + hh] * LOG2E; }
+    if (F.vcu == 0 && tid_ < 129) { float* BIAS = (float*)(ws + WS_BIAS);
+        for (int g = 0; g < 3; ++g) for (int hh = 0; hh < 2; ++hh) BIAS[(g * 2 + hh) * 129 + tid_] = P.rel_bias[T5B[g][tid_] * 6 + g * 2 + hh] * LOG2E; }
     LAS float* scr = (LAS float*)(F.lds + F.wave * 16384);
     const int gw = F.vcu * 8 + F.wave, NGW = F.G * 8;
     const WItem items[9] = {
-        {P.ffn1_w_gu, P.ffn1_norm, (bf16_t*)(ws + WS_WGU1), D, NGU, 1}, {P.w_in, P.mix_norm, (bf16_t*)(ws + WS_WIN), D, INCOLS, 2}, {P.ffn2_w_gu, P.ffn2_norm, (bf16_t*)(ws + WS_WGU2), D, NGU, 1},
-        {P.ffn1_w_down, nullptr, (bf16_t*)(ws + WS_WD1), FF, D, 0}, {P.ffn2_w_down, nullptr, (bf16_t*)(ws + WS_WD2), FF, D, 0}, {P.w_out, nullptr, (bf16_t*)(ws + WS_WOUT), D, D, 0},
-        {P.w_br_sb, nullptr, (bf16_t*)(ws + WS_WSB), 384, D, 0}, {P.w_br_dil, nullptr, (bf16_t*)(ws + WS_WDIL), 128, D, 0}, {P.w_br_x, nullptr, (bf16_t*)(ws + WS_WX), 256, D, 0}};
+        {P.ffn1_w_gu, P.ffn1_norm, (bf16_t*)(ws + WS_WGU1), D, NGU, 1, D, 0}, {P.w_in, P.mix_norm, (bf16_t*)(ws + WS_WIN), D, INCOLS, 2, D, 0}, {P.ffn2_w_gu, P.ffn2_norm, (bf16_t*)(ws + WS_WGU2), D, NGU, 1, D, 0},
+        {P.ffn1_w_down, nullptr, (bf16_t*)(ws + WS_WD1), FF, D, 0, FF, 0}, {P.ffn2_w_down, nullptr, (bf16_t*)(ws + WS_WD2), FF, D, 0, FF, 0}, {P.w_out, nullptr, (bf16_t*)(ws + WS_WOUT), D, D, 0, D, 0},
+#if USE_FOLD
+        {P.w_br_sb, nullptr, (bf16_t*)(ws + WS_WSB), 384, D, 0, NOC, 0}, {P.w_br_dil, nullptr, (bf16_t*)(ws + WS_WSB), 128, D, 0, NOC, 384}, {P.w_br_x, nullptr, (bf16_t*)(ws + WS_WSB), 256, D, 0, NOC, 512}};
+#else
+        {P.w_br_sb, nullptr, (bf16_t*)(ws + WS_WSB2), 384, D, 0, 384, 0}, {P.w_br_dil, nullptr, (bf16_t*)(ws + WS_WDIL), 128, D, 0, 128, 0}, {P.w_br_x, nullptr, (bf16_t*)(ws + WS_WX), 256, D, 0, 256, 0}};
+#endif
     for (int rpt_ = 0; rpt_ <= P0_REP_T; ++rpt_) {
     int itbase = 0;
 #pragma unroll
     for (int w = 0; w < 9; ++w) { const int n_it = (items[w].K / 64) * (items[w].N / 32);
         int first = (gw - itbase % NGW + NGW) % NGW;
-        for (int it = first; it < n_it; it += NGW) p0_transpose_item(items[w].W, items[w].gain, items[w].K, items[w].N, items[w].WT, items[w].kind, scr, it, F.lane);
+        for (int it = first; it < n_it; it += NGW) p0_transpose_item(items[w].W, items[w].gain, items[w].K, items[w].N, items[w].WT, items[w].kind, items[w].ldk, items[w].koff, scr, it, lane_);
         itbase += n_it; } }
     for (int rpr_ = 0; rpr_ <= P0_REP_R; ++rpr_)
     for (int m = gw; m < M; m += 2 * NGW) { const int m2 = m + NGW;
-        const GAS f32x4* x0 = (const GAS f32x4*)(P.x + (size_t)m * D) + F.lane; const GAS f32x4* x1 = (const GAS f32x4*)(P.x + (size_t)(m2 < M ? m2 : m) * D) + F.lane;
+        const GAS f32x4* x0 = (const GAS f32x4*)(P.x + (size_t)m * D) + lane_; const GAS f32x4* x1 = (const GAS f32x4*)(P.x + (size_t)(m2 < M ? m2 : m) * D) + lane_;
         f32x4 v0[4], v1[4]; float s0 = 0.f, s1 = 0.f;
 #pragma unroll
         for (int j = 0; j < 4; ++j) { v0[j] = x0[64 * j]; v1[j] = x1[64 * j]; }
 #pragma unroll
         for (int j = 0; j < 4; ++j) { s0 += (v0[j].x * v0[j].x + v0[j].y * v0[j].y) + (v0[j].z * v0[j].z + v0[j].w * v0[j].w); s1 += (v1[j].x * v1[j].x + v1[j].y * v1[j].y) + (v1[j].z * v1[j].z + v1[j].w * v1[j].w); }
         s0 = wave_sum(s0); s1 = wave_sum(s1);
-        GAS unsigned long long* o0 = (GAS unsigned long long*)((bf16_t*)(ws + WS_XB) + (size_t)m * D) + F.lane;
+        GAS unsigned long long* o0 = (GAS unsigned long long*)((bf16_t*)(ws + WS_XB) + (size_t)m * D) + lane_;
 #pragma unroll
         for (int j = 0; j < 4; ++j) o0[64 * j] = (unsigned long long)pk2(v0[j].x, v0[j].y) | ((unsigned long long)pk2(v0[j].z, v0[j].w) << 32);
-        if (F.lane == 0) ((float*)(ws + WS_RSTD0))[m] = 1.0f / sqrtf(s0 * (1.0f / D) + EPS);
-        if (m2 < M) { GAS unsigned long long* o1 = (GAS unsigned long long*)((bf16_t*)(ws + WS_XB) + (size_t)m2 * D) + F.lane;
+        if (lane_ == 0) ((float*)(ws + WS_RSTD0))[m] = 1.0f / sqrtf(s0 * (1.0f / D) + EPS);
+        if (m2 < M) { GAS unsigned long long* o1 = (GAS unsigned long long*)((bf16_t*)(ws + WS_XB) + (size_t)m2 * D) + lane_;
 #pragma unroll
             for (int j = 0; j < 4; ++j) o1[64 * j] = (unsigned long long)pk2(v1[j].x, v1[j].y) | ((unsigned long long)pk2(v1[j].z, v1[j].w) << 32);
-            if (F.lane == 0) ((float*)(ws + WS_RSTD0))[m2] = 1.0f / sqrtf(s1 * (1.0f / D) + EPS); } }
+            if (lane_ == 0) ((float*)(ws + WS_RSTD0))[m2] = 1.0f / sqrtf(s1 * (1.0f / D) + EPS); } }
 }
 
 #ifndef REP_MASK
@@ -844,50 +914,56 @@
     Frame F;
     F.lds = (LAS unsigned char*)lds;
     F.MISC = (volatile LAS unsigned*)(F.lds + MISC_OFF);
-    F.tid = threadIdx.x; F.lane = F.tid & 63; F.wave = __builtin_amdgcn_readfirstlane(F.tid >> 6);
+    F.wave = __builtin_amdgcn_readfirstlane(threadIdx.x >> 6);
     F.G = gridDim.x; { const int bx = blockIdx.x; F.vcu = (F.G % 8 == 0) ? (bx % 8) * (F.G / 8) + bx / 8 : bx; }
     const Ptrs& P = args.P;
     unsigned char* ws = P.ws;
     F.ctl = (gu32*)(ws + WS_CTL);
-    for (int u = F.tid; u < (LDS_BYTES - LDSCTL_OFF) / 4; u += 512) ((LAS unsigned*)(F.lds + LDSCTL_OFF))[u] = 0u;
+    for (int u = F.wave * 64 + lane_now(); u < (LDS_BYTES - LDSCTL_OFF) / 4; u += 512) ((LAS unsigned*)(F.lds + LDSCTL_OFF))[u] = 0u;
     __syncthreads();
-    XcdBarrier bar; bar.bar = (unsigned*)(F.ctl + CW_BAR); bar.x = 0; bar.st = nullptr;
-    if (args.use_bar) bar = xcd_barrier_post((unsigned*)(F.ctl + CW_BAR), F.MISC + 8);
+    XcdBarrier bar; bar.wave = F.wave; bar.bar = (unsigned*)(F.ctl + CW_BAR); bar.x = 0; bar.st = nullptr;
+    if (args.use_bar) bar = xcd_barrier_post((unsigned*)(F.ctl + CW_BAR), F.MISC + 8, F.wave);
     const int lo = args.ph_lo, hi = args.ph_hi;
 #define IN(k) (lo <= (k) && (k) < hi)
 #define SEAM(k) do { if (IN(k) && IN((k) + 1)) xcd_barrier(bar); } while (0)
-    bf16_t *XB = (bf16_t*)(ws + WS_XB), *OC = XB, *H = (bf16_t*)(ws + WS_BIG), *QKV = H, *G = (bf16_t*)(ws + WS_G);
-    float *MACC = (float*)(ws + WS_BIG), *SS1 = (float*)(ws + WS_SS1), *SS2 = (float*)(ws + WS_SS2), *RSTD0 = (float*)(ws + WS_RSTD0);
+    bf16_t *XB = (bf16_t*)(ws + WS_XB), *OC = (bf16_t*)P.out  , *H = (bf16_t*)(ws + WS_BIG), *QKV = H, *G = (bf16_t*)(ws + WS_G);
+    bf16_t* MACC = (bf16_t*)(ws + WS_BIG); float *SS1 = (float*)(ws + WS_SS1), *SS2 = (float*)(ws + WS_SS2), *RSTD0 = (float*)(ws + WS_RSTD0);
     const int cblk = (int)blockIdx.x;
 
     _Pragma("unroll") for (int rp_ = 0; rp_ <= ((REP_MASK >> 0) & 1); ++rp_) if (IN(0)) { if (rp_) xcd_barrier(bar); p0_prologue(F, P); } SEAM(0);
     _Pragma("unroll") for (int rp_ = 0; rp_ <= ((REP_MASK >> 1) & 1); ++rp_) if (IN(1)) { if (rp_) xcd_barrier(bar); pg8::Gemm g{XB, (const bf16_t*)(ws + WS_WGU1), M, NGU, D, D}; pg8::StaticOrder So; So.init(M, NGU, F.G, cblk);
         pg8::EpiFfnUp E{H, RSTD0, nullptr}; pg8::gemm_phase(F.lds, g, So, E, F.wave); } SEAM(1);
     _Pragma("unroll") for (int rp_ = 0; rp_ <= ((REP_MASK >> 2) & 1); ++rp_) if (IN(2)) { if (rp_) xcd_barrier(bar); pg8::Gemm g{H, (const bf16_t*)(ws + WS_WD1), M, D, FF, FF}; pg8::StaticOrder So; So.init(M, D, F.G, cblk);
-        pg8::EpiRes E{P.x, P.out, XB, SS1, 0.5f}; pg8::gemm_phase(F.lds, g, So, E, F.wave); } SEAM(2);
+        pg8::EpiRes<false, false, true> E{P.x, nullptr, nullptr, XB, SS1, 0.5f}; pg8::gemm_phase(F.lds, g, So, E, F.wave); } SEAM(2);
     _Pragma("unroll") for (int rp_ = 0; rp_ <= ((REP_MASK >> 3) & 1); ++rp_) if (IN(3)) { if (rp_) xcd_barrier(bar); pg8::Gemm g{XB, (const bf16_t*)(ws + WS_WIN), M, INCOLS, D, D}; pg8::StaticOrder So; So.init(M, INCOLS, F.G, cblk);
-        pg8::EpiWin E{QKV, G, SS1, P.dil_q_gain, P.dil_k_gain, P.x_q_gain}; pg8::gemm_phase(F.lds, g, So, E, F.wave); } SEAM(3);
+        pg8::EpiWin E{QKV, G, SS1, P.dil_q_gain, P.dil_k_gain, P.x_q_gain, nullptr, (bf16_t*)(ws + 57 * MiB)}; pg8::gemm_phase(F.lds, g, So, E, F.wave); } SEAM(3);
     _Pragma("unroll") for (int rp_ = 0; rp_ <= ((REP_MASK >> 4) & 1); ++rp_) if (IN(4)) { if (rp_) xcd_barrier(bar);
-        LAS float* tbl = (LAS float*)(F.lds + att::LDS_TBL); const float* BIAS = (const float*)(ws + WS_BIAS);
-        for (int e = F.tid; e < 6 * att::TBLN; e += 512) { const int t = e / att::TBLN, s = e % att::TBLN; tbl[e] = (s >= 1 && s <= 129) ? BIAS[t * 129 + s - 1] : att::NEG; }
+        LAS float* tbl = (LAS float*)(F.lds + att::LDS_TBL); const float* BIAS = (const float*)(ws + WS_BIAS); const int lane_ = lane_now();
+        for (int e = F.wave * 64 + lane_; e < 6 * att::TBLN; e += 512) { const int t = e / att::TBLN, s = e % att::TBLN; tbl[e] = (s >= 1 && s <= 129) ? BIAS[t * 129 + s - 1] : att::NEG; }
         __syncthreads();
         LAS unsigned char* vst = F.lds + att::LDS_VST + F.wave * att::WSTAGE;
         const int gw = F.vcu * 8 + F.wave, NGW = F.G * 8;
-        for (int id = gw; id < 2048; id += NGW) att::dil_unit(id, QKV, OC, tbl, vst, F.lane);
-        for (int id = gw; id < 4096; id += NGW) att::mem_unit(id, QKV, (const bf16_t*)(ws + WS_MK), (const bf16_t*)(ws + WS_MVT), OC, vst, F.lane);
-        for (int id = gw; id < 6144; id += NGW) att::sb_unit(id, QKV, OC, vst, F.lane);
+        for (int id = gw; id < 2048; id += NGW) att::dil_unit(id, QKV, OC, tbl, vst, lane_);
+        for (int id = gw; id < 4096; id += NGW) att::mem_unit(id, QKV, (const bf16_t*)(ws + WS_MK), (const bf16_t*)(ws + WS_MVT), OC, vst, lane_);
+        for (int id = gw; id < 6144; id += NGW) att::sb_unit(id, QKV, OC, vst, lane_);
         asm volatile("s_waitcnt vmcnt(0) lgkmcnt(0)" ::: "memory"); __syncthreads();
     } SEAM(4);
     _Pragma("unroll") for (int rp_ = 0; rp_ <= ((REP_MASK >> 5) & 1); ++rp_) if (IN(5)) { if (rp_) xcd_barrier(bar); pg8::StaticOrder So; So.init(M, D, F.G, cblk);
-        { pg8::Gemm g{OC, (const bf16_t*)(ws + WS_WSB), M, D, 384, NOC}; pg8::EpiBranch<0> E{G, MACC}; pg8::gemm_phase(F.lds, g, So, E, F.wave); }
-        { pg8::Gemm g{OC + 384, (const bf16_t*)(ws + WS_WDIL), M, D, 128, NOC}; pg8::EpiBranch<1> E{G, MACC}; pg8::gemm_phase(F.lds, g, So, E, F.wave); }
+#if USE_FOLD
+        { pg8::Gemm g{OC, (const bf16_t*)(ws + WS_WSB), M, D, NOC, NOC}; pg8::EpiMerge E{G}; pg8::gemm_phase(F.lds, g, So, E, F.wave); } } SEAM(5);
+#else
+        _Pragma("unroll") for (int r5_ = 0; r5_ <= P5_REP; ++r5_) {
+          { pg8::Gemm g{OC, (const bf16_t*)(ws + WS_WSB2), M, D, 384, NOC}; pg8::EpiBranch<0> E{G, MACC}; pg8::gemm_phase(F.lds, g, So, E, F.wave); }
+          { pg8::Gemm g{OC + 384, (const bf16_t*)(ws + WS_WDIL), M, D, 128, NOC}; pg8::EpiBranch<1> E{G, MACC}; pg8::gemm_phase(F.lds, g, So, E, F.wave); }
+        }
         { pg8::Gemm g{OC + 512, (const bf16_t*)(ws + WS_WX), M, D, 256, NOC}; pg8::EpiBranch<2> E{G, MACC}; pg8::gemm_phase(F.lds, g, So, E, F.wave); } } SEAM(5);
+#endif
     _Pragma("unroll") for (int rp_ = 0; rp_ <= ((REP_MASK >> 6) & 1); ++rp_) if (IN(6)) { if (rp_) xcd_barrier(bar); pg8::Gemm g{G, (const bf16_t*)(ws + WS_WOUT), M, D, D, NGATE}; pg8::StaticOrder So; So.init(M, D, F.G, cblk);
-        pg8::EpiRes E{P.out, P.out, XB, SS2, 1.0f}; pg8::gemm_phase(F.lds, g, So, E, F.wave); } SEAM(6);
+        pg8::EpiRes<true, false, true> E{nullptr, XB, nullptr, XB, SS2, 1.0f}; pg8::gemm_phase(F.lds, g, So, E, F.wave); } SEAM(6);
     _Pragma("unroll") for (int rp_ = 0; rp_ <= ((REP_MASK >> 7) & 1); ++rp_) if (IN(7)) { if (rp_) xcd_barrier(bar); pg8::Gemm g{XB, (const bf16_t*)(ws + WS_WGU2), M, NGU, D, D}; pg8::StaticOrder So; So.init(M, NGU, F.G, cblk);
         pg8::EpiFfnUp E{H, nullptr, SS2}; pg8::gemm_phase(F.lds, g, So, E, F.wave); } SEAM(7);
     _Pragma("unroll") for (int rp_ = 0; rp_ <= ((REP_MASK >> 8) & 1); ++rp_) if (IN(8)) { if (rp_) xcd_barrier(bar); pg8::Gemm g{H, (const bf16_t*)(ws + WS_WD2), M, D, FF, FF}; pg8::StaticOrder So; So.init(M, D, F.G, cblk);
-        pg8::EpiRes E{P.out, P.out, nullptr, nullptr, 0.5f}; pg8::gemm_phase(F.lds, g, So, E, F.wave); }
+        pg8::EpiRes<true, true, false> E{nullptr, XB, P.out, nullptr, nullptr, 0.5f}; pg8::gemm_phase(F.lds, g, So, E, F.wave); }
 #undef IN
 #undef SEAM
 }
@@ -916,7 +992,7 @@
     unsigned char* ws = a.P.ws; const Ptrs& P = a.P;
     (void)hipMemsetAsync(ws + WS_CTL, 0, CTL_ZERO_BYTES, stream);
     if (ONE_LAUNCH && MEGA_MASK == 0x1ff) { a.ph_lo = 0; a.ph_hi = NPHASE; a.use_bar = 1; hipLaunchKernelGGL(mega_fwd, dim3(grid), dim3(512), LDS_BYTES, stream, a); return; }
-    float *SS1 = (float*)(ws + WS_SS1), *SS2 = (float*)(ws + WS_SS2), *RSTD0 = (float*)(ws + WS_RSTD0), *BIAS = (float*)(ws + WS_BIAS);
+    bf16_t* MACC = (bf16_t*)(ws + WS_BIG); float *SS1 = (float*)(ws + WS_SS1), *SS2 = (float*)(ws + WS_SS2), *RSTD0 = (float*)(ws + WS_RSTD0), *BIAS = (float*)(ws + WS_BIAS);
     bf16_t *MK = (bf16_t*)(ws + WS_MK), *MVT = (bf16_t*)(ws + WS_MVT), *XB = (bf16_t*)(ws + WS_XB), *OC = XB, *H = (bf16_t*)(ws + WS_BIG), *QKV = H, *G = (bf16_t*)(ws + WS_G);
     for (int p = 0; p < NPHASE; ++p) {
         const bool mega = (MEGA_MASK >> p) & 1;
```

After: 1.873 ms. -6.2%, faster.
